# Kernel optimization log

Hardware: AMD Instinct MI355X
Metric: run time of the kernel (lower is better)

The kernel has to match this reference:

```python
"""Four-layer hybrid decoder trunk (causal).

Even layers: RMSNorm -> one combined input projection whose columns are split between
  mixer A (RWKV-7 time mixing, 8 heads x 64, data-dependent decay, generalised delta-rule
  matrix state) and mixer B (gMLP-style chunked spatial gating, 4 groups x 128 channels,
  causal 128x128 position mixing inside 128-position chunks) -> concat -> one output projection.
Odd layers: RMSNorm -> one combined input projection split between mixer C (Conformer
  convolution module: GLU -> causal depthwise conv width 31 -> LayerNorm -> swish) and
  mixer D (multi-scale causal pooling, 4 channel groups with trailing windows 2/4/8/16,
  pool(x) - x, per-group linear map, per-channel scale) -> concat -> one output projection.
Every layer: residual add, then RMSNorm -> SwiGLU FFN -> residual add. Final RMSNorm.

Input x: (BATCH, SEQ, D_MODEL) float32. Output: (BATCH, SEQ, D_MODEL).
"""
import jax, jax.numpy as jnp
from jax import lax

D_MODEL = 1024
BATCH = 16
SEQ = 4096
DEPTH = 4

N_EVEN = (DEPTH + 1) // 2
N_ODD = DEPTH // 2
A_W = D_MODEL // 2
A_HEAD_DIM = 64
A_HEADS = A_W // A_HEAD_DIM
W_LORA = 64
A_LORA = 64
G_LORA = 128
P_A = 3 * A_W + W_LORA + A_LORA + G_LORA
LNX_EPS = 64e-5
B_W = D_MODEL // 2
B_GROUPS = 4
B_GROUP_DIM = B_W // B_GROUPS
CHUNK = 128
P_EVEN = P_A + 2 * B_W
C_W = D_MODEL // 2
CONV_WIDTH = 31
D_W = D_MODEL // 2
POOL_WINDOWS = (2, 4, 8, 16)
POOL_GROUP_DIM = D_W // len(POOL_WINDOWS)
P_ODD = 2 * C_W + D_W
FFN_HIDDEN = ((8 * D_MODEL + 3 * 256 - 1) // (3 * 256)) * 256
RMS_EPS = 1e-5
LN_EPS = 1e-5


F32 = jnp.float32


def _rms_norm(x, g):
    x32 = x.astype(F32)
    y = x32 * lax.rsqrt(jnp.mean(jnp.square(x32), -1, keepdims=True) + RMS_EPS) * g
    return y.astype(x.dtype)


def _layer_norm(x, g, b):
    x32 = x.astype(F32)
    mu = jnp.mean(x32, -1, keepdims=True)
    var = jnp.mean(jnp.square(x32 - mu), -1, keepdims=True)
    return ((x32 - mu) * lax.rsqrt(var + LN_EPS) * g + b).astype(x.dtype)


def _rwkv7_scan(r, w, k, v, a, b):
    """All inputs (B, S, H, N) float32. State S: (B, H, N_v, N_k).
    S_t = S_{t-1} diag(w_t) + (S_{t-1} a_t) b_t^T + v_t k_t^T ;  y_t = S_t r_t."""
    bsz, _, h, n = r.shape

    def step(state, inp):
        r_t, w_t, k_t, v_t, a_t, b_t = inp
        sa = jnp.einsum('bhvk,bhk->bhv', state, a_t)
        state = (state * w_t[:, :, None, :] + sa[..., None] * b_t[:, :, None, :]
                 + v_t[..., None] * k_t[:, :, None, :])
        y_t = jnp.einsum('bhvk,bhk->bhv', state, r_t)
        return state, y_t

    xs = tuple(jnp.swapaxes(t, 0, 1) for t in (r, w, k, v, a, b))
    s0 = jnp.zeros((bsz, h, n, n), F32)
    _, ys = lax.scan(step, s0, xs)
    return jnp.swapaxes(ys, 0, 1)


def _even_mixer(h, w_in, mu, w0, w_up, a0, a_up, g_up, k_k, k_a, r_k, lnx_g, lnx_b,
                bn_g, bn_b, sp_w, sp_b, w_out):
    bsz, s, _ = h.shape
    proj = h @ w_in
    pa, pb = proj[..., :P_A], proj[..., P_A:]
    shifted = jnp.pad(pa, ((0, 0), (1, 0), (0, 0)))[:, :s]
    pa = pa + (shifted - pa) * mu
    r, k, v, wd, ad, gd = jnp.split(
        pa, [A_W, 2 * A_W, 3 * A_W, 3 * A_W + W_LORA, 3 * A_W + W_LORA + A_LORA], axis=-1)
    w_log = -jax.nn.softplus(-(w0 + jnp.tanh(wd) @ w_up).astype(F32)) - 0.5
    decay = jnp.exp(-jnp.exp(w_log))
    a = jax.nn.sigmoid(a0 + ad @ a_up)
    g = jax.nn.sigmoid(gd) @ g_up
    heads = lambda t: t.reshape(bsz, s, A_HEADS, A_HEAD_DIM).astype(F32)
    kk = heads(k * k_k)
    kk = kk / jnp.maximum(jnp.sqrt(jnp.sum(kk * kk, -1, keepdims=True)), 1e-12)
    k = k * (1 + (a - 1) * k_a)
    rh, kh, vh, ah = heads(r), heads(k), heads(v), heads(a)
    y = _rwkv7_scan(rh, heads(decay), kh, vh, -kk, kk * ah)
    ym = jnp.mean(y, -1, keepdims=True)
    yv = jnp.mean(jnp.square(y - ym), -1, keepdims=True)
    y = ((y - ym) * lax.rsqrt(yv + LNX_EPS)).reshape(bsz, s, A_W) * lnx_g + lnx_b
    bonus = jnp.sum(rh * kh * r_k, -1, keepdims=True) * vh
    y_a = ((y + bonus.reshape(bsz, s, A_W)) * g).astype(h.dtype)
    gb = jax.nn.gelu(pb, approximate=False)
    u, z = gb[..., :B_W], gb[..., B_W:]
    z = _layer_norm(z, bn_g, bn_b)
    zc = z.reshape(bsz, s // CHUNK, CHUNK, B_GROUPS, B_GROUP_DIM)
    mask = jnp.tril(jnp.ones((CHUNK, CHUNK), sp_w.dtype))
    sz = jnp.einsum('gij,bcjgd->bcigd', sp_w * mask, zc) + jnp.transpose(sp_b)[:, :, None]
    y_b = (u * sz.reshape(bsz, s, B_W)).astype(h.dtype)
    return jnp.concatenate([y_a, y_b], axis=-1) @ w_out


def _odd_mixer(h, w_in, conv_w, conv_b, cn_g, cn_b, pool_w, pool_scale, w_out):
    bsz, s, _ = h.shape
    proj = h @ w_in
    cv, cg, d = jnp.split(proj, [C_W, 2 * C_W], axis=-1)
    glu = cv * jax.nn.sigmoid(cg)
    conv = lax.conv_general_dilated(
        glu, conv_w[:, None, :].astype(glu.dtype), window_strides=(1,),
        padding=[(CONV_WIDTH - 1, 0)], dimension_numbers=('NWC', 'WIO', 'NWC'),
        feature_group_count=C_W) + conv_b
    y_c = jax.nn.silu(_layer_norm(conv, cn_g, cn_b))
    d32 = d.astype(F32)
    cs = jnp.cumsum(d32, axis=1)
    t_idx = jnp.arange(s)
    outs = []
    for gi, win in enumerate(POOL_WINDOWS):
        lo, hi = gi * POOL_GROUP_DIM, (gi + 1) * POOL_GROUP_DIM
        c = cs[:, :, lo:hi]
        c_full = jnp.pad(c, ((0, 0), (win, 0), (0, 0)))
        total = c_full[:, win:] - c_full[:, :s]
        count = jnp.minimum(t_idx + 1, win).astype(F32)
        outs.append(total / count[None, :, None] - d32[:, :, lo:hi])
    pooled = jnp.stack(outs, axis=2).astype(h.dtype)
    y_d = jnp.einsum('bsgi,gio->bsgo', pooled, pool_w).reshape(bsz, s, D_W) * pool_scale
    return jnp.concatenate([y_c, y_d.astype(h.dtype)], axis=-1) @ w_out


def _swiglu(h, w_gate, w_up, w_down):
    return (jax.nn.silu(h @ w_gate) * (h @ w_up)) @ w_down


def setup_inputs(seed: int = 0) -> dict:
    key = jax.random.key(seed)
    keys = jax.random.split(key, 40)
    ctr = [0]

    def nk():
        ctr[0] += 1
        return keys[ctr[0] - 1]

    def nrm(shape, scale):
        return jax.random.normal(nk(), shape, F32) * scale

    def unif(shape, lo, hi):
        return jax.random.uniform(nk(), shape, F32, lo, hi)

    NE, NO, D = N_EVEN, N_ODD, D_MODEL
    return {
        "x": nrm((BATCH, SEQ, D), 1.0),
        "mix_norm_g": 1.0 + nrm((DEPTH, D), 0.02),
        "ffn_norm_g": 1.0 + nrm((DEPTH, D), 0.02),
        "final_norm_g": 1.0 + nrm((D,), 0.02),
        "ev_w_in": nrm((NE, D, P_EVEN), D ** -0.5),
        "ev_shift_mu": unif((NE, P_A), 0.0, 1.0),
        "ev_w0": unif((NE, A_W), -6.5, -1.5),
        "ev_w_up": nrm((NE, W_LORA, A_W), 0.5 * W_LORA ** -0.5),
        "ev_a0": nrm((NE, A_W), 0.1),
        "ev_a_up": nrm((NE, A_LORA, A_W), A_LORA ** -0.5),
        "ev_g_up": nrm((NE, G_LORA, A_W), G_LORA ** -0.5),
        "ev_k_k": 0.85 + nrm((NE, A_W), 0.02),
        "ev_k_a": 1.0 + nrm((NE, A_W), 0.02),
        "ev_r_k": nrm((NE, A_HEADS, A_HEAD_DIM), 0.1),
        "ev_lnx_g": 1.0 + nrm((NE, A_W), 0.02),
        "ev_lnx_b": nrm((NE, A_W), 0.02),
        "ev_bnorm_g": 1.0 + nrm((NE, B_W), 0.02),
        "ev_bnorm_b": nrm((NE, B_W), 0.02),
        "ev_spatial_w": nrm((NE, B_GROUPS, CHUNK, CHUNK), CHUNK ** -0.5),
        "ev_spatial_b": 1.0 + nrm((NE, B_GROUPS, CHUNK), 0.1),
        "ev_w_out": nrm((NE, D, D), D ** -0.5),
        "od_w_in": nrm((NO, D, P_ODD), D ** -0.5),
        "od_conv_w": nrm((NO, CONV_WIDTH, C_W), CONV_WIDTH ** -0.5),
        "od_conv_b": nrm((NO, C_W), 0.02),
        "od_cnorm_g": 1.0 + nrm((NO, C_W), 0.02),
        "od_cnorm_b": nrm((NO, C_W), 0.02),
        "od_pool_w": nrm((NO, len(POOL_WINDOWS), POOL_GROUP_DIM, POOL_GROUP_DIM), POOL_GROUP_DIM ** -0.5),
        "od_pool_scale": 1.0 + nrm((NO, D_W), 0.1),
        "od_w_out": nrm((NO, D, D), D ** -0.5),
        "ffn_w_gate": nrm((DEPTH, D, FFN_HIDDEN), D ** -0.5),
        "ffn_w_up": nrm((DEPTH, D, FFN_HIDDEN), D ** -0.5),
        "ffn_w_down": nrm((DEPTH, FFN_HIDDEN, D), FFN_HIDDEN ** -0.5),
    }


def reference(x, mix_norm_g, ffn_norm_g, final_norm_g,
              ev_w_in, ev_shift_mu, ev_w0, ev_w_up, ev_a0, ev_a_up, ev_g_up,
              ev_k_k, ev_k_a, ev_r_k, ev_lnx_g, ev_lnx_b, ev_bnorm_g, ev_bnorm_b,
              ev_spatial_w, ev_spatial_b, ev_w_out,
              od_w_in, od_conv_w, od_conv_b, od_cnorm_g, od_cnorm_b,
              od_pool_w, od_pool_scale, od_w_out,
              ffn_w_gate, ffn_w_up, ffn_w_down):
    h = x
    for layer in range(DEPTH):
        i = layer // 2
        hn = _rms_norm(h, mix_norm_g[layer])
        if layer % 2 == 0:
            mix = _even_mixer(hn, ev_w_in[i], ev_shift_mu[i], ev_w0[i], ev_w_up[i],
                              ev_a0[i], ev_a_up[i], ev_g_up[i], ev_k_k[i], ev_k_a[i],
                              ev_r_k[i], ev_lnx_g[i], ev_lnx_b[i], ev_bnorm_g[i],
                              ev_bnorm_b[i], ev_spatial_w[i], ev_spatial_b[i], ev_w_out[i])
        else:
            mix = _odd_mixer(hn, od_w_in[i], od_conv_w[i], od_conv_b[i], od_cnorm_g[i],
                             od_cnorm_b[i], od_pool_w[i], od_pool_scale[i], od_w_out[i])
        h = h + mix.astype(h.dtype)
        ff = _swiglu(_rms_norm(h, ffn_norm_g[layer]), ffn_w_gate[layer], ffn_w_up[layer],
                     ffn_w_down[layer])
        h = h + ff.astype(h.dtype)
    return _rms_norm(h, final_norm_g)
```

## Files before the change

kernel.hip:

```cpp
#include <hip/hip_runtime.h>
#include <hip/hip_cooperative_groups.h>
#include <cstdio>
#include <cstdint>
namespace pg8 {
#define PG8_LAS __attribute__((address_space(3)))
typedef unsigned short bf16_t;
typedef short bf16x8 __attribute__((ext_vector_type(8)));
typedef float f32x4 __attribute__((ext_vector_type(4)));
typedef unsigned u32x4 __attribute__((ext_vector_type(4)));
constexpr int BM = 256, BK = 64, HALF = 128, HTB = HALF * BK * 2  , STAGE_BYTES = 8 * HTB, NXCD = 8, WGM = 8;

__host__ __device__ __forceinline__ int lds_byte(int r, int c) { const int st = (r >> 4) * 2 + (c >> 5), rr = r & 15, cc = c & 31, ob = rr * 64 + cc * 2; return st * 1024 + (ob ^ (((ob >> 9) & 1) << 5)); }
__host__ __device__ __forceinline__ void stage_rc(int b, int& R, int& C) { const int st = b / 1024, sb = b % 1024, swz = sb ^ (((sb >> 9) & 1) << 5); R = (st >> 1) * 16 + swz / 64; C = (st & 1) * 32 + (swz % 64) / 2; }
__host__ __device__ __forceinline__ int perm32(int rho) { const int n = rho >> 4, i = rho & 15; return 8 * (i >> 2) + 4 * n + (i & 3); }

struct Unit { int pm, pn; };
struct Gemm { const bf16_t* A; const bf16_t* Bt; int M, N, K; };

struct StaticOrder {
    int nM, nN, nwg, G, c;
    __host__ __device__ void init(int M, int N, int G_, int c_) { nM = M / BM; nN = N / BM; nwg = nM * nN; G = G_; c = c_; }
    __host__ __device__ bool next(int i, Unit& u) const {
        const long L = (long)i * G + c; if (L >= nwg) return false;
        int wgid = (int)L; { const int q = nwg / NXCD, r = nwg % NXCD, xcd = wgid % NXCD, off = wgid / NXCD; wgid = (xcd < r ? xcd * (q + 1) : r * (q + 1) + (xcd - r) * q) + off; }
        const int nig = WGM * nN, gid = wgid / nig, fm = gid * WGM, gsz = (nM - fm) < WGM ? (nM - fm) : WGM;
        u.pm = fm + ((wgid % nig) % gsz); u.pn = (wgid % nig) / gsz; return true;
    }
    __device__ __forceinline__ void a_ready(const Unit&) const {}
    __device__ __forceinline__ void done(const Unit&) const {}
};

__device__ __forceinline__ unsigned cvt_pk_bf16(float lo, float hi) { unsigned r; asm volatile("v_cvt_pk_bf16_f32 %0, %1, %2" : "=v"(r) : "v"(lo), "v"(hi)); return r; }
typedef float f32x2 __attribute__((ext_vector_type(2)));
__device__ __forceinline__ f32x2 gelu_pk(f32x2 v) {
    const f32x2 av = __builtin_elementwise_abs(v), d = av * 0.2316418882f + 1.0f;
    f32x2 t; t.x = __builtin_amdgcn_rcpf(d.x); t.y = __builtin_amdgcn_rcpf(d.y);
    f32x2 q = t * 0.5307027145f + (-0.7265760135f); q = q * t + 0.7107068705f; q = q * t + (-0.142248368f); q = q * t + 0.127414796f; q = q * t;
    const f32x2 s = (v * v) * (-0.72134752044f);
    f32x2 e; e.x = __builtin_amdgcn_exp2f(s.x); e.y = __builtin_amdgcn_exp2f(s.y);
    const f32x2 m = v * (q * e), r = v - m;
    f32x2 o; o.x = v.x < 0.f ? m.x : r.x; o.y = v.y < 0.f ? m.y : r.y; return o;
}

struct EpiProj {
    static constexpr bool PERM = true, AFTER_DRAIN = false;
    bf16_t* O; int ldc; int gelu_from;
    __device__ __forceinline__ void operator()(const f32x4 (&acc)[2][2][4][2], const Unit& u, int wr, int wc, int fr, int fq) const {
        const int row0 = u.pm * BM + wr * 64 + fr; const int col0 = u.pn * BM + wc * 32 + 8 * fq; const bool act = u.pn >= gelu_from;
#pragma unroll
        for (int ai = 0; ai < 2; ++ai)
#pragma unroll
            for (int m = 0; m < 4; ++m) { bf16_t* rowp = O + (size_t)(row0 + ai * HALF + m * 16) * ldc + col0;
#pragma unroll
                for (int bj = 0; bj < 2; ++bj) { f32x4 v0 = acc[ai][bj][m][0], v1 = acc[ai][bj][m][1];
                    if (act) { f32x2 a = gelu_pk((f32x2){v0[0], v0[1]}), b = gelu_pk((f32x2){v0[2], v0[3]}), c = gelu_pk((f32x2){v1[0], v1[1]}), d = gelu_pk((f32x2){v1[2], v1[3]});
                        v0 = (f32x4){a.x, a.y, b.x, b.y}; v1 = (f32x4){c.x, c.y, d.x, d.y}; }
                    u32x4 w; w.x = cvt_pk_bf16(v0[0], v0[1]); w.y = cvt_pk_bf16(v0[2], v0[3]); w.z = cvt_pk_bf16(v1[0], v1[1]); w.w = cvt_pk_bf16(v1[2], v1[3]);
                    *(u32x4*)(rowp + bj * HALF) = w; } }
    }
};
template <bool BASE_F32> struct EpiResT {
    static constexpr bool PERM = true, AFTER_DRAIN = false;
    const float* basef; const bf16_t* baseh; bf16_t* hout; int ldc;
    __device__ __forceinline__ void operator()(const f32x4 (&acc)[2][2][4][2], const Unit& u, int wr, int wc, int fr, int fq) const {
        const int row0 = u.pm * BM + wr * 64 + fr, col0 = u.pn * BM + wc * 32 + 8 * fq;
#pragma unroll
        for (int ai = 0; ai < 2; ++ai)
#pragma unroll
            for (int mp = 0; mp < 2; ++mp) {
                if constexpr (BASE_F32) {
                    f32x4 bs[2][2][2];
#pragma unroll
                    for (int mm = 0; mm < 2; ++mm)
#pragma unroll
                        for (int bj = 0; bj < 2; ++bj)
#pragma unroll
                            for (int n = 0; n < 2; ++n) bs[mm][bj][n] = *(const f32x4*)(basef + (size_t)(row0 + ai * HALF + (2 * mp + mm) * 16) * ldc + col0 + bj * HALF + n * 4);
#pragma unroll
                    for (int mm = 0; mm < 2; ++mm)
#pragma unroll
                        for (int bj = 0; bj < 2; ++bj) { const int m = 2 * mp + mm; const f32x4 h0 = bs[mm][bj][0] + acc[ai][bj][m][0], h1 = bs[mm][bj][1] + acc[ai][bj][m][1];
                            u32x4 w; w.x = cvt_pk_bf16(h0[0], h0[1]); w.y = cvt_pk_bf16(h0[2], h0[3]); w.z = cvt_pk_bf16(h1[0], h1[1]); w.w = cvt_pk_bf16(h1[2], h1[3]);
                            *(u32x4*)(hout + (size_t)(row0 + ai * HALF + m * 16) * ldc + col0 + bj * HALF) = w; }
                } else {
                    u32x4 bs[2][2];
#pragma unroll
                    for (int mm = 0; mm < 2; ++mm)
#pragma unroll
                        for (int bj = 0; bj < 2; ++bj) bs[mm][bj] = *(const u32x4*)(baseh + (size_t)(row0 + ai * HALF + (2 * mp + mm) * 16) * ldc + col0 + bj * HALF);
#pragma unroll
                    for (int mm = 0; mm < 2; ++mm)
#pragma unroll
                        for (int bj = 0; bj < 2; ++bj) { const int m = 2 * mp + mm; const u32x4 q = bs[mm][bj]; const f32x4 a0 = acc[ai][bj][m][0], a1 = acc[ai][bj][m][1];
                            u32x4 w;
                            w.x = cvt_pk_bf16(__builtin_bit_cast(float, q.x << 16) + a0[0], __builtin_bit_cast(float, q.x & 0xffff0000u) + a0[1]);
                            w.y = cvt_pk_bf16(__builtin_bit_cast(float, q.y << 16) + a0[2], __builtin_bit_cast(float, q.y & 0xffff0000u) + a0[3]);
                            w.z = cvt_pk_bf16(__builtin_bit_cast(float, q.z << 16) + a1[0], __builtin_bit_cast(float, q.z & 0xffff0000u) + a1[1]);
                            w.w = cvt_pk_bf16(__builtin_bit_cast(float, q.w << 16) + a1[2], __builtin_bit_cast(float, q.w & 0xffff0000u) + a1[3]);
                            *(u32x4*)(hout + (size_t)(row0 + ai * HALF + m * 16) * ldc + col0 + bj * HALF) = w; }
                }
                asm volatile("" ::: "memory"); }
    }
};
template <bool BASE_F32, bool FINAL> struct EpiResX {
    static constexpr bool PERM = true, AFTER_DRAIN = false;
    const float* basef; const bf16_t* baseh; bf16_t* hout; bf16_t* hn; float* outf; const float* gain; int ldc;
    unsigned* xbuf; unsigned* cnt; unsigned target; PG8_LAS unsigned char* lds;
    __device__ __forceinline__ void operator()(f32x4 (&acc)[2][2][4][2], const Unit& u, int wr, int wc, int fr_, int fq_) const {
        int fr = fr_, fq = fq_; asm volatile("" : "+v"(fr), "+v"(fq));
        const int lane = fq * 16 + fr, wid = wr * 4 + wc, tid = wid * 64 + lane;
        PG8_LAS float* P = (PG8_LAS float*)(lds + 131072); PG8_LAS float* S = (PG8_LAS float*)(lds + 131072 + 4096);
        const int row0 = u.pm * BM + wr * 64 + fr, col0 = u.pn * BM + wc * 32 + 8 * fq;
        if constexpr (BASE_F32) {
#pragma unroll
            for (int ai = 0; ai < 2; ++ai)
#pragma unroll
                for (int mp = 0; mp < 2; ++mp) { f32x4 bsf[2][2][2];
#pragma unroll
                    for (int mm = 0; mm < 2; ++mm)
#pragma unroll
                        for (int bj = 0; bj < 2; ++bj) { const size_t off = (size_t)(row0 + ai * HALF + (2 * mp + mm) * 16) * ldc + col0 + bj * HALF; bsf[mm][bj][0] = *(const f32x4*)(basef + off); bsf[mm][bj][1] = *(const f32x4*)(basef + off + 4); }
#pragma unroll
                    for (int mm = 0; mm < 2; ++mm)
#pragma unroll
                        for (int bj = 0; bj < 2; ++bj) { const int m = 2 * mp + mm; acc[ai][bj][m][0] += bsf[mm][bj][0]; acc[ai][bj][m][1] += bsf[mm][bj][1]; }
                    asm volatile("" ::: "memory"); }
        } else {
#pragma unroll
            for (int ai = 0; ai < 2; ++ai) { u32x4 bsh[4][2];
#pragma unroll
                for (int m = 0; m < 4; ++m)
#pragma unroll
                    for (int bj = 0; bj < 2; ++bj) bsh[m][bj] = *(const u32x4*)(baseh + (size_t)(row0 + ai * HALF + m * 16) * ldc + col0 + bj * HALF);
#pragma unroll
                for (int m = 0; m < 4; ++m)
#pragma unroll
                    for (int bj = 0; bj < 2; ++bj) { const u32x4 q = bsh[m][bj];
                        acc[ai][bj][m][0] += (f32x4){__builtin_bit_cast(float, q.x << 16), __builtin_bit_cast(float, q.x & 0xffff0000u), __builtin_bit_cast(float, q.y << 16), __builtin_bit_cast(float, q.y & 0xffff0000u)};
                        acc[ai][bj][m][1] += (f32x4){__builtin_bit_cast(float, q.z << 16), __builtin_bit_cast(float, q.z & 0xffff0000u), __builtin_bit_cast(float, q.w << 16), __builtin_bit_cast(float, q.w & 0xffff0000u)}; }
                asm volatile("" ::: "memory"); }
        }
#pragma unroll
        for (int ai = 0; ai < 2; ++ai)
#pragma unroll
            for (int m = 0; m < 4; ++m) { float ss = 0.f;
#pragma unroll
                for (int bj = 0; bj < 2; ++bj) { const f32x4 h0 = acc[ai][bj][m][0], h1 = acc[ai][bj][m][1];
                    ss += ((h0[0] * h0[0] + h0[1] * h0[1]) + (h0[2] * h0[2] + h0[3] * h0[3])) + ((h1[0] * h1[0] + h1[1] * h1[1]) + (h1[2] * h1[2] + h1[3] * h1[3])); }
                ss += __builtin_bit_cast(float, __builtin_amdgcn_ds_bpermute((lane ^ 16) << 2, __builtin_bit_cast(int, ss)));
                ss += __builtin_bit_cast(float, __builtin_amdgcn_ds_bpermute((lane ^ 32) << 2, __builtin_bit_cast(int, ss)));
                if (fq == 0) P[(ai * HALF + wr * 64 + m * 16 + fr) * 4 + wc] = ss; }
        asm volatile("s_waitcnt lgkmcnt(0)" ::: "memory"); __builtin_amdgcn_s_barrier(); asm volatile("" ::: "memory");
        if (wid < 4) {
            const f32x4 p = *(const PG8_LAS f32x4*)(P + tid * 4); const float bs = (p[0] + p[1]) + (p[2] + p[3]);
            __hip_atomic_store(xbuf + ((size_t)(u.pm * BM + tid) * 4 + u.pn), __builtin_bit_cast(unsigned, bs), __ATOMIC_RELAXED, __HIP_MEMORY_SCOPE_AGENT);
            asm volatile("s_waitcnt vmcnt(0)" ::: "memory");
            if (lane == 0) __hip_atomic_fetch_add(cnt + 64 * u.pm, 1u, __ATOMIC_RELAXED, __HIP_MEMORY_SCOPE_AGENT);
        }
        if (wid == 0) {
            unsigned spins = 0;
            while ((unsigned)__builtin_amdgcn_readfirstlane((int)__hip_atomic_load(cnt + 64 * u.pm, __ATOMIC_RELAXED, __HIP_MEMORY_SCOPE_AGENT)) < target) { __builtin_amdgcn_s_sleep(1); if (++spins > (1u << 21)) break; }
        }
        asm volatile("s_waitcnt vmcnt(0) lgkmcnt(0)" ::: "memory"); __builtin_amdgcn_s_barrier(); asm volatile("" ::: "memory");
        if (wid < 4) {
            const unsigned* slot = xbuf + (size_t)(u.pm * BM + tid) * 4; float s = 0.f;
#pragma unroll
            for (int q = 0; q < 4; ++q) s += __builtin_bit_cast(float, __hip_atomic_load(slot + q, __ATOMIC_RELAXED, __HIP_MEMORY_SCOPE_AGENT));
            S[tid] = __builtin_amdgcn_rsqf(s * (1.0f / 1024.0f) + 1e-5f);
        }
        asm volatile("s_waitcnt vmcnt(0) lgkmcnt(0)" ::: "memory"); __builtin_amdgcn_s_barrier(); asm volatile("" ::: "memory");
        asm volatile("" : "+v"(fr), "+v"(fq));
        const int row0b = u.pm * BM + wr * 64 + fr, col0b = u.pn * BM + wc * 32 + 8 * fq;
        f32x4 gv[2][2];
#pragma unroll
        for (int bj = 0; bj < 2; ++bj) { gv[bj][0] = *(const f32x4*)(gain + col0b + bj * HALF); gv[bj][1] = *(const f32x4*)(gain + col0b + bj * HALF + 4); }
#pragma unroll
        for (int ai = 0; ai < 2; ++ai)
#pragma unroll
            for (int m = 0; m < 4; ++m) { const float r = S[ai * HALF + wr * 64 + m * 16 + fr]; const size_t off = (size_t)(row0b + ai * HALF + m * 16) * ldc + col0b;
#pragma unroll
                for (int bj = 0; bj < 2; ++bj) { const f32x4 h0 = acc[ai][bj][m][0], h1 = acc[ai][bj][m][1]; const f32x4 v0 = h0 * r * gv[bj][0], v1 = h1 * r * gv[bj][1];
                    if constexpr (!FINAL) { u32x4 w; w.x = cvt_pk_bf16(h0[0], h0[1]); w.y = cvt_pk_bf16(h0[2], h0[3]); w.z = cvt_pk_bf16(h1[0], h1[1]); w.w = cvt_pk_bf16(h1[2], h1[3]); *(u32x4*)(hout + off + bj * HALF) = w; }
                    if constexpr (FINAL) { *(f32x4*)(outf + off + bj * HALF) = v0; *(f32x4*)(outf + off + bj * HALF + 4) = v1; }
                    else { u32x4 w; w.x = cvt_pk_bf16(v0[0], v0[1]); w.y = cvt_pk_bf16(v0[2], v0[3]); w.z = cvt_pk_bf16(v1[0], v1[1]); w.w = cvt_pk_bf16(v1[2], v1[3]);
                        *(u32x4*)(hn + off + bj * HALF) = w; } } }
    }
};
struct EpiSwiGLU {
    static constexpr bool PERM = true, AFTER_DRAIN = false;
    bf16_t* O; int ldc;
    __device__ __forceinline__ void operator()(const f32x4 (&acc)[2][2][4][2], const Unit& u, int wr, int wc, int fr, int fq) const {
        const int row0 = u.pm * BM + wr * 64 + fr; const int col0 = u.pn * HALF + wc * 32 + 8 * fq;
#pragma unroll
        for (int ai = 0; ai < 2; ++ai)
#pragma unroll
            for (int m = 0; m < 4; ++m) { bf16_t* rowp = O + (size_t)(row0 + ai * HALF + m * 16) * ldc + col0;
                float o[8];
#pragma unroll
                for (int n = 0; n < 2; ++n)
#pragma unroll
                    for (int j = 0; j < 4; ++j) { const float g = acc[ai][0][m][n][j], up = acc[ai][1][m][n][j];
                        o[n * 4 + j] = g * __builtin_amdgcn_rcpf(1.0f + __builtin_amdgcn_exp2f(-1.44269504f * g)) * up; }
                u32x4 w; w.x = cvt_pk_bf16(o[0], o[1]); w.y = cvt_pk_bf16(o[2], o[3]); w.z = cvt_pk_bf16(o[4], o[5]); w.w = cvt_pk_bf16(o[6], o[7]);
                *(u32x4*)rowp = w; }
    }
};
template <class Epi, class Sched, bool ALIGN_EPI = false, bool SP2 = false>
__device__ __forceinline__ void gemm_phase(PG8_LAS unsigned char* lds, const Gemm g, const Sched& S, const Epi& E) {
    int tid_ = threadIdx.x; asm volatile("" : "+v"(tid_)); const int tid = tid_, wid = __builtin_amdgcn_readfirstlane(tid >> 6), lane = tid & 63, wr = wid >> 2, wc = wid & 3, fr = lane & 15, fq = lane >> 4;
    const int K = g.K, nt = K / BK;
    unsigned voffA[2], voffB[2];
#pragma unroll
    for (int i = 0; i < 2; ++i) { int R, C; stage_rc(tid * 16 + i * 8192, R, C); const int Rb = Epi::PERM ? ((R & ~31) + perm32(R & 31)) : R;
        voffA[i] = (unsigned)(R * K + C) * 2u; voffB[i] = (unsigned)(Rb * K + C) * 2u; }
    const size_t kstep = (size_t)(BK * 2);
    const size_t hstep = (size_t)HALF * K * 2;
    const size_t tstep = 2 * hstep;
    const unsigned ldsw = (unsigned)wid * 1024u;
    const int aoff = lds_byte(wr * 64 + fr, fq * 8), boff = lds_byte(wc * 32 + fr, fq * 8);
#define PG8_SA(b, h) (((b) * 2 + (h)) * HTB)
#define PG8_SB(b, h) ((4 + (b) * 2 + (h)) * HTB)
#define PG8_STAGE(bufoff, gbase, voff) do { _Pragma("unroll") for (int _i = 0; _i < 2; ++_i) \
        __builtin_amdgcn_global_load_lds((const unsigned*)((const char*)(gbase) + (voff)[_i]), (PG8_LAS unsigned*)(lds + (bufoff) + ldsw + _i * 8192), 16, 0, 0); } while (0)
#define PG8_LDA(dst, b, h) do { _Pragma("unroll") for (int m = 0; m < 4; ++m) _Pragma("unroll") for (int k = 0; k < 2; ++k) dst[m][k] = *(const PG8_LAS bf16x8*)(lds + PG8_SA(b, h) + aoff + m * 2048 + k * 1024); } while (0)
#define PG8_LDB(dst, b, h) do { _Pragma("unroll") for (int n = 0; n < 2; ++n) _Pragma("unroll") for (int k = 0; k < 2; ++k) dst[n][k] = *(const PG8_LAS bf16x8*)(lds + PG8_SB(b, h) + boff + n * 2048 + k * 1024); } while (0)
#define PG8_MMA(ai, bj, At, Bt) do { __builtin_amdgcn_s_setprio(1); _Pragma("unroll") for (int m = 0; m < 4; ++m) _Pragma("unroll") for (int n = 0; n < 2; ++n) _Pragma("unroll") for (int k = 0; k < 2; ++k) \
        acc[ai][bj][m][n] = __builtin_amdgcn_mfma_f32_16x16x32_bf16(Bt[n][k], At[m][k], acc[ai][bj][m][n], 0, 0, 0); __builtin_amdgcn_s_setprio(0); } while (0)
#define PG8_WAIT_V(n) asm volatile("s_waitcnt vmcnt(" #n ")" ::: "memory")
#define PG8_WAIT_L(n) asm volatile("s_waitcnt lgkmcnt(" #n ")" ::: "memory")
#define PG8_BAR __builtin_amdgcn_s_barrier()
#define PG8_SCHED __builtin_amdgcn_sched_barrier(0)
    Unit cur, nxt; int ui = 0;
    if (!S.next(0, cur)) return;
    f32x4 acc[2][2][4][2];
#pragma unroll
    for (int a = 0; a < 2; ++a)
#pragma unroll
        for (int b = 0; b < 2; ++b)
#pragma unroll
            for (int m = 0; m < 4; ++m)
#pragma unroll
                for (int n = 0; n < 2; ++n) acc[a][b][m][n] = (f32x4){0.f, 0.f, 0.f, 0.f};
    bf16x8 At[4][2], B0[2][2], B1[2][2];
    const char* cA = (const char*)g.A + (size_t)cur.pm * tstep; const char* cB = (const char*)g.Bt + (size_t)cur.pn * tstep;
    S.a_ready(cur);
    if constexpr (SP2) {
        PG8_STAGE(PG8_SB(0, 0), cB, voffB); PG8_STAGE(PG8_SB(0, 1), cB + hstep, voffB); PG8_STAGE(PG8_SA(0, 0), cA, voffA); PG8_STAGE(PG8_SA(0, 1), cA + hstep, voffA);
        if (wr == 1) PG8_BAR;
        PG8_WAIT_V(2); PG8_BAR;
        PG8_STAGE(PG8_SB(1, 0), cB + kstep, voffB); PG8_STAGE(PG8_SA(1, 0), cA + kstep, voffA); PG8_STAGE(PG8_SB(1, 1), cB + hstep + kstep, voffB);
        PG8_WAIT_V(6); PG8_BAR;
    } else {
        PG8_STAGE(PG8_SB(0, 0), cB, voffB); PG8_STAGE(PG8_SA(0, 0), cA, voffA); PG8_STAGE(PG8_SB(0, 1), cB + hstep, voffB); PG8_STAGE(PG8_SA(0, 1), cA + hstep, voffA);
        if (wr == 1) PG8_BAR;
        PG8_WAIT_V(4); PG8_BAR;
        PG8_STAGE(PG8_SB(1, 0), cB + kstep, voffB); PG8_STAGE(PG8_SA(1, 0), cA + kstep, voffA); PG8_STAGE(PG8_SB(1, 1), cB + hstep + kstep, voffB);
        PG8_WAIT_V(6); PG8_BAR;
    }
    for (;;) {
        const bool has_next = S.next(ui + 1, nxt);
        const char* nA = has_next ? (const char*)g.A + (size_t)nxt.pm * tstep : cA; const char* nB = has_next ? (const char*)g.Bt + (size_t)nxt.pn * tstep : cB;
        for (int t = 0; t < nt; t += 2) {
            const bool last = (t == nt - 2);
            const char* a1 = cA + (size_t)(t + 1) * kstep;
            const char* a2 = last ? nA : cA + (size_t)(t + 2) * kstep; const char* b2 = last ? nB : cB + (size_t)(t + 2) * kstep;
            const char* a3 = a2 + kstep; const char* b3 = b2 + kstep;
            if (last && has_next) S.a_ready(nxt);
            if constexpr (SP2) {
            PG8_LDB(B0, 0, 0); PG8_LDB(B1, 0, 1); PG8_SCHED; PG8_LDA(At, 0, 0); PG8_STAGE(PG8_SA(1, 1), a1 + hstep, voffA);
            PG8_WAIT_V(8); PG8_WAIT_L(0); PG8_BAR; PG8_MMA(0, 0, At, B0); PG8_MMA(0, 1, At, B1); PG8_BAR; PG8_SCHED;
            PG8_LDA(At, 0, 1); PG8_STAGE(PG8_SB(0, 0), b2, voffB); PG8_STAGE(PG8_SB(0, 1), b2 + hstep, voffB); PG8_STAGE(PG8_SA(0, 0), a2, voffA);
            PG8_WAIT_V(8); PG8_WAIT_L(0); PG8_BAR; PG8_MMA(1, 0, At, B0); PG8_MMA(1, 1, At, B1); PG8_BAR; PG8_SCHED;
            PG8_LDB(B0, 1, 0); PG8_LDB(B1, 1, 1); PG8_SCHED; PG8_LDA(At, 1, 0); PG8_STAGE(PG8_SA(0, 1), a2 + hstep, voffA);
            PG8_WAIT_V(8); PG8_WAIT_L(0); PG8_BAR; PG8_MMA(0, 0, At, B0); PG8_MMA(0, 1, At, B1); PG8_BAR; PG8_SCHED;
            PG8_LDA(At, 1, 1); PG8_STAGE(PG8_SB(1, 0), b3, voffB); PG8_STAGE(PG8_SB(1, 1), b3 + hstep, voffB); PG8_STAGE(PG8_SA(1, 0), a3, voffA);
            PG8_WAIT_V(8); PG8_WAIT_L(0); PG8_BAR; PG8_MMA(1, 0, At, B0); PG8_MMA(1, 1, At, B1); PG8_BAR; PG8_SCHED;
            } else {
            PG8_LDB(B0, 0, 0); PG8_SCHED; PG8_LDA(At, 0, 0); PG8_STAGE(PG8_SA(1, 1), a1 + hstep, voffA);
            PG8_WAIT_L(8); PG8_BAR; PG8_WAIT_L(0); PG8_MMA(0, 0, At, B0); PG8_BAR; PG8_SCHED;
            PG8_LDB(B1, 0, 1); PG8_STAGE(PG8_SB(0, 0), b2, voffB);
            PG8_BAR; PG8_WAIT_L(0); PG8_MMA(0, 1, At, B1); PG8_BAR;
            PG8_LDA(At, 0, 1); PG8_STAGE(PG8_SA(0, 0), a2, voffA);
            PG8_BAR; PG8_WAIT_L(0); PG8_MMA(1, 0, At, B0); PG8_BAR; PG8_SCHED;
            PG8_STAGE(PG8_SB(0, 1), b2 + hstep, voffB);
            PG8_WAIT_V(6); PG8_BAR; PG8_MMA(1, 1, At, B1); PG8_BAR;
            PG8_LDB(B0, 1, 0); PG8_SCHED; PG8_LDA(At, 1, 0); PG8_STAGE(PG8_SA(0, 1), a2 + hstep, voffA);
            PG8_WAIT_L(8); PG8_BAR; PG8_WAIT_L(0); PG8_MMA(0, 0, At, B0); PG8_BAR; PG8_SCHED;
            PG8_LDB(B1, 1, 1); PG8_STAGE(PG8_SB(1, 0), b3, voffB);
            PG8_BAR; PG8_WAIT_L(0); PG8_MMA(0, 1, At, B1); PG8_BAR;
            PG8_LDA(At, 1, 1); PG8_STAGE(PG8_SA(1, 0), a3, voffA);
            PG8_BAR; PG8_WAIT_L(0); PG8_MMA(1, 0, At, B0); PG8_BAR; PG8_SCHED;
            PG8_STAGE(PG8_SB(1, 1), b3 + hstep, voffB);
            PG8_WAIT_V(6); PG8_BAR; PG8_MMA(1, 1, At, B1); PG8_BAR;
            }
        }
        if constexpr (ALIGN_EPI) { if (wr == 0) PG8_BAR; }
        if constexpr (!Epi::AFTER_DRAIN) { E(acc, cur, wr, wc, fr, fq); S.done(cur); }
        if (!has_next) break;
#pragma unroll
        for (int a = 0; a < 2; ++a)
#pragma unroll
            for (int b = 0; b < 2; ++b)
#pragma unroll
                for (int m = 0; m < 4; ++m)
#pragma unroll
                    for (int n = 0; n < 2; ++n) acc[a][b][m][n] = (f32x4){0.f, 0.f, 0.f, 0.f};
        cur = nxt; cA = nA; cB = nB; ++ui;
        if constexpr (ALIGN_EPI) { if (wr == 1) PG8_BAR; }
    }
    PG8_WAIT_V(0);
    if constexpr (!ALIGN_EPI) { if (wr == 0) PG8_BAR; }
    PG8_BAR;
    if constexpr (Epi::AFTER_DRAIN) { E.fused(acc, cur, wr, wc, fr, fq, lds, wid, lane); S.done(cur); }
#undef PG8_SA
#undef PG8_SB
#undef PG8_STAGE
#undef PG8_LDA
#undef PG8_LDB
#undef PG8_MMA
#undef PG8_WAIT_V
#undef PG8_WAIT_L
#undef PG8_BAR
#undef PG8_SCHED
}
}

namespace cg = cooperative_groups;
#define LAS __attribute__((address_space(3)))
typedef unsigned short bf16;
typedef float f32x4 __attribute__((ext_vector_type(4)));
typedef float f32x2 __attribute__((ext_vector_type(2)));
typedef short bf16x8 __attribute__((ext_vector_type(8)));
typedef unsigned u32x4 __attribute__((ext_vector_type(4)));
typedef unsigned u32x2 __attribute__((ext_vector_type(2)));

constexpr int NT = 65536, DM = 1024, SEQ = 4096, NB = 16, DEPTH = 4;
constexpr int P_EVEN = 2816, P_A = 1792, P_ODD = 1536, FF = 2816;
constexpr int NTHREADS = 512, NWAVES = 8;
constexpr int LDS_BYTES = 147456;
constexpr int XB_LDS_OFF = LDS_BYTES - 64;

constexpr size_t MiB = 1u << 20;
constexpr size_t WS_EVIN = 0;
constexpr size_t WS_ODIN = 11 * MiB;
constexpr size_t WS_WOUT = 17 * MiB;
constexpr size_t WS_GU   = 25 * MiB;
constexpr size_t WS_DN   = 69 * MiB;
constexpr size_t WS_SPW  = 91 * MiB;
constexpr size_t WS_GUPT = WS_SPW + 256 * 1024;
constexpr size_t WS_WUPT = WS_GUPT + 256 * 1024;
constexpr size_t WS_AUPT = WS_WUPT + 128 * 1024;
constexpr size_t WS_BON  = 92 * MiB;
constexpr size_t WS_HN   = 96 * MiB;
constexpr size_t WS_PROJ = 224 * MiB;
constexpr size_t WS_YCAT = 576 * MiB;
constexpr size_t WS_YS   = 704 * MiB;
constexpr size_t WS_H    = 832 * MiB;
constexpr size_t WS_CTL  = 960 * MiB;
constexpr size_t WS_CNT  = WS_CTL + 16384;
constexpr size_t WS_XB   = WS_CTL + 262144;
constexpr size_t WS_END  = 963 * MiB;

struct Args { const float* in[32]; float* out; unsigned char* ws; };

__device__ __forceinline__ unsigned f2bf(float f) { unsigned u = __builtin_bit_cast(unsigned, f); return (u + 0x7fffu + ((u >> 16) & 1u)) >> 16; }
__device__ __forceinline__ unsigned pk2(float lo, float hi) { unsigned r; asm volatile("v_cvt_pk_bf16_f32 %0, %1, %2" : "=v"(r) : "v"(lo), "v"(hi)); return r; }
__device__ __forceinline__ float bflo(unsigned w) { return __builtin_bit_cast(float, w << 16); }
__device__ __forceinline__ float bfhi(unsigned w) { return __builtin_bit_cast(float, w & 0xffff0000u); }
__device__ __forceinline__ float bf1(bf16 b) { return __builtin_bit_cast(float, ((unsigned)b) << 16); }
__device__ __forceinline__ float sigmoidf_(float x) { return __builtin_amdgcn_rcpf(1.0f + __builtin_amdgcn_exp2f(-1.44269504f * x)); }

template <int CTRL> __device__ __forceinline__ float dppf(float x) { const int v = __builtin_bit_cast(int, x); return __builtin_bit_cast(float, __builtin_amdgcn_update_dpp(v, v, CTRL, 0xF, 0xF, true)); }
__device__ __forceinline__ float sum8(float x)  { x += dppf<0xB1>(x); x += dppf<0x4E>(x); x += dppf<0x141>(x); return x; }
__device__ __forceinline__ float sum16(float x) { x += dppf<0xB1>(x); x += dppf<0x4E>(x); x += dppf<0x141>(x); x += dppf<0x140>(x); return x; }
__device__ __forceinline__ float rdl(float x, int l) { return __builtin_bit_cast(float, __builtin_amdgcn_readlane(__builtin_bit_cast(int, x), l)); }
__device__ __forceinline__ float wave_sum(float v) { v = sum16(v); return (rdl(v, 0) + rdl(v, 16)) + (rdl(v, 32) + rdl(v, 48)); }
__device__ __forceinline__ float shx(float v, int lane, int o) { return __builtin_bit_cast(float, __builtin_amdgcn_ds_bpermute((lane ^ o) << 2, __builtin_bit_cast(int, v))); }
#define LDS_WAIT() asm volatile("s_waitcnt lgkmcnt(0)" ::: "memory")

__device__ __forceinline__ void transpose_item(const float* W, int ldw, int k0, int n0, bf16* WT, int ldt, int drow0, LAS float* scr, int lane) {
#pragma unroll 8
    for (int i = 0; i < 32; ++i) { const int kk = 2 * i + (lane >> 5); scr[kk * 33 + (lane & 31)] = W[(size_t)(k0 + kk) * ldw + n0 + (lane & 31)]; }
    LDS_WAIT(); asm volatile("" ::: "memory");
    const int c = lane & 7;
#pragma unroll
    for (int j = 0; j < 4; ++j) { const int n = (lane >> 3) + 8 * j; const LAS float* s = scr + (8 * c) * 33 + n;
        u32x4 o; o.x = pk2(s[0 * 33], s[1 * 33]); o.y = pk2(s[2 * 33], s[3 * 33]); o.z = pk2(s[4 * 33], s[5 * 33]); o.w = pk2(s[6 * 33], s[7 * 33]);
        *(u32x4*)(WT + (size_t)(drow0 + n) * ldt + k0 + 8 * c) = o; }
    LDS_WAIT(); asm volatile("" ::: "memory");
}

__device__ __forceinline__ void prep_phase(const Args& a, LAS unsigned char* lds) {
    int tid_ = threadIdx.x; asm volatile("" : "+v"(tid_)); const int tid = tid_, lane = tid & 63, wave = tid >> 6;
    LAS float* scr = (LAS float*)(lds + wave * 8704);
    const int gw = blockIdx.x * NWAVES + wave, NGW = gridDim.x * NWAVES;
    unsigned char* ws = a.ws;
    constexpr int I_EVIN = 16 * 88, I_ODIN = 16 * 48, I_EVO = 16 * 32, I_ODO = 8 * 32, I_GU = 16 * 88, I_DN = 44 * 32, I_LW = 16, I_LG = 32;
    constexpr int NITEMS = 2 * I_EVIN + 2 * I_ODIN + 2 * I_EVO + 2 * I_ODO + 8 * I_GU + 4 * I_DN + 4 * I_LW + 2 * I_LG;
    for (int it = gw; it < NITEMS; it += NGW) {
        int r = it;
        if (r < 2 * I_EVIN) { const int i = r / I_EVIN; r %= I_EVIN; const int kb = r / 88, nb = r % 88;
            transpose_item(a.in[4] + (size_t)i * DM * P_EVEN, P_EVEN, kb * 64, nb * 32, (bf16*)(ws + WS_EVIN) + (size_t)i * P_EVEN * DM, DM, nb * 32, scr, lane); continue; } r -= 2 * I_EVIN;
        if (r < 2 * I_ODIN) { const int i = r / I_ODIN; r %= I_ODIN; const int kb = r / 48, nb = r % 48;
            transpose_item(a.in[21] + (size_t)i * DM * P_ODD, P_ODD, kb * 64, nb * 32, (bf16*)(ws + WS_ODIN) + (size_t)i * P_ODD * DM, DM, nb * 32, scr, lane); continue; } r -= 2 * I_ODIN;
        if (r < 2 * I_EVO) { const int i = r / I_EVO; r %= I_EVO; const int kb = r / 32, nb = r % 32;
            transpose_item(a.in[20] + (size_t)i * DM * DM, DM, kb * 64, nb * 32, (bf16*)(ws + WS_WOUT) + (size_t)(2 * i) * DM * DM, DM, nb * 32, scr, lane); continue; } r -= 2 * I_EVO;
        if (r < 2 * I_ODO) { const int i = r / I_ODO; r %= I_ODO; const int kb = r / 32, nb = r % 32;
            transpose_item(a.in[28] + (size_t)i * DM * DM, DM, kb * 64, nb * 32, (bf16*)(ws + WS_WOUT) + (size_t)(2 * i + 1) * DM * DM, DM, nb * 32, scr, lane); continue; } r -= 2 * I_ODO;
        if (r < 8 * I_GU) { const int l = r / (2 * I_GU); r %= 2 * I_GU; const int up = r / I_GU; r %= I_GU; const int kb = r / 88, nb = r % 88; const int n0 = nb * 32;
            transpose_item((up ? a.in[30] : a.in[29]) + (size_t)l * DM * FF, FF, kb * 64, n0, (bf16*)(ws + WS_GU) + (size_t)l * 2 * FF * DM, DM, (n0 >> 7) * 256 + (n0 & 127) + up * 128, scr, lane); continue; } r -= 8 * I_GU;
        if (r < 4 * I_DN) { const int l = r / I_DN; r %= I_DN; const int kb = r / 32, nb = r % 32;
            transpose_item(a.in[31] + (size_t)l * FF * DM, DM, kb * 64, nb * 32, (bf16*)(ws + WS_DN) + (size_t)l * DM * FF, FF, nb * 32, scr, lane); continue; } r -= 4 * I_DN;
        if (r < 4 * I_LW) { const int which = r / (2 * I_LW); r %= 2 * I_LW; const int i = r / I_LW; const int nb = r % I_LW;
            transpose_item((which ? a.in[9] : a.in[7]) + (size_t)i * 64 * 512, 512, 0, nb * 32, (bf16*)(ws + (which ? WS_AUPT : WS_WUPT)) + (size_t)i * 512 * 64, 64, nb * 32, scr, lane); continue; } r -= 4 * I_LW;
        { const int i = r / I_LG; r %= I_LG; const int kb = r / 16, nb = r % 16;
            transpose_item(a.in[10] + (size_t)i * 128 * 512, 512, kb * 64, nb * 32, (bf16*)(ws + WS_GUPT) + (size_t)i * 512 * 128, 128, nb * 32, scr, lane); }
    }
    const int gt = blockIdx.x * NTHREADS + tid, NGT = gridDim.x * NTHREADS;
    for (int e = gt; e < 2 * 4 * 128 * 128; e += NGT) { const int j = e & 127, i = (e >> 7) & 127; const float v = (j <= i) ? a.in[18][e] : 0.f; ((bf16*)(ws + WS_SPW))[e] = (bf16)f2bf(v); }
    for (int e = gt; e < 2 * 1024 * 4 * 16; e += NGT) {
        const int o = e & 1023, ib = (e >> 10) & 15, g = (e >> 14) & 3, i = e >> 16;
        const float* pw = a.in[26] + ((size_t)(i * 4 + g) * 128 + ib * 8) * 128; const float* sc = a.in[27] + i * 512 + g * 128; const float* wo = a.in[28] + (size_t)i * DM * DM + (size_t)(512 + g * 128) * DM + o;
        float acc[8];
#pragma unroll
        for (int q = 0; q < 8; ++q) acc[q] = 0.f;
        for (int j = 0; j < 128; ++j) { const float wv = wo[(size_t)j * DM] * sc[j];
#pragma unroll
            for (int q = 0; q < 8; ++q) acc[q] += pw[q * 128 + j] * wv; }
        u32x4 w; w.x = pk2(acc[0], acc[1]); w.y = pk2(acc[2], acc[3]); w.z = pk2(acc[4], acc[5]); w.w = pk2(acc[6], acc[7]);
        *(u32x4*)((bf16*)(ws + WS_WOUT) + (size_t)(2 * i + 1) * DM * DM + (size_t)o * DM + 512 + g * 128 + ib * 8) = w;
    }
}

__device__ __forceinline__ void rmsnorm_phase(const float* __restrict__ xin, const bf16* __restrict__ hb, const float* __restrict__ g, bf16* __restrict__ hn, bf16* __restrict__ hstream) {
    int tid_ = threadIdx.x; asm volatile("" : "+v"(tid_)); const int lane = tid_ & 63, wave = tid_ >> 6; const int gw = blockIdx.x * NWAVES + wave, NGW = gridDim.x * NWAVES;
    f32x4 gv[4];
#pragma unroll
    for (int j = 0; j < 4; ++j) gv[j] = ((const f32x4*)g)[lane + 64 * j];
    if (xin) {
        for (int m = gw; m < NT; m += NGW) {
            f32x4 v[4]; float s = 0.f; const f32x4* xr = (const f32x4*)(xin + (size_t)m * DM) + lane;
#pragma unroll
            for (int j = 0; j < 4; ++j) v[j] = xr[64 * j];
#pragma unroll
            for (int j = 0; j < 4; ++j) s += (v[j].x * v[j].x + v[j].y * v[j].y) + (v[j].z * v[j].z + v[j].w * v[j].w);
            const float r = 1.0f / sqrtf(wave_sum(s) * (1.f / DM) + 1e-5f);
            u32x2* o8 = (u32x2*)(hn + (size_t)m * DM) + lane; u32x2* s8 = (u32x2*)(hstream + (size_t)m * DM) + lane;
#pragma unroll
            for (int j = 0; j < 4; ++j) { u32x2 w; w.x = pk2(v[j].x * r * gv[j].x, v[j].y * r * gv[j].y); w.y = pk2(v[j].z * r * gv[j].z, v[j].w * r * gv[j].w); o8[64 * j] = w;
                u32x2 q; q.x = pk2(v[j].x, v[j].y); q.y = pk2(v[j].z, v[j].w); s8[64 * j] = q; }
        }
    } else {
        for (int m = gw; m < NT; m += 4 * NGW) {
            u32x2 w[4][4];
#pragma unroll
            for (int q = 0; q < 4; ++q) { const u32x2* xr = (const u32x2*)(hb + (size_t)(m + q * NGW) * DM) + lane;
#pragma unroll
                for (int j = 0; j < 4; ++j) w[q][j] = (m + q * NGW < NT) ? xr[64 * j] : (u32x2){0u, 0u}; }
#pragma unroll
            for (int q = 0; q < 4; ++q) { f32x4 v[4]; float s = 0.f;
#pragma unroll
                for (int j = 0; j < 4; ++j) { v[j] = (f32x4){bflo(w[q][j].x), bfhi(w[q][j].x), bflo(w[q][j].y), bfhi(w[q][j].y)}; s += (v[j].x * v[j].x + v[j].y * v[j].y) + (v[j].z * v[j].z + v[j].w * v[j].w); }
                const float r = 1.0f / sqrtf(wave_sum(s) * (1.f / DM) + 1e-5f);
                u32x2* o8 = (u32x2*)(hn + (size_t)(m + q * NGW) * DM) + lane;
#pragma unroll
                for (int j = 0; j < 4; ++j) { u32x2 o; o.x = pk2(v[j].x * r * gv[j].x, v[j].y * r * gv[j].y); o.y = pk2(v[j].z * r * gv[j].z, v[j].w * r * gv[j].w); if (m + q * NGW < NT) o8[64 * j] = o; } }
        }
    }
}
__device__ __forceinline__ void final_norm_phase(const bf16* hb, float* out, const float* g) {
    int tid_ = threadIdx.x; asm volatile("" : "+v"(tid_)); const int lane = tid_ & 63, wave = tid_ >> 6; const int gw = blockIdx.x * NWAVES + wave, NGW = gridDim.x * NWAVES;
    f32x4 gv[4];
#pragma unroll
    for (int j = 0; j < 4; ++j) gv[j] = ((const f32x4*)g)[lane + 64 * j];
    for (int m = gw; m < NT; m += NGW) {
        const u32x2* xr = (const u32x2*)(hb + (size_t)m * DM) + lane; f32x4 v[4]; float s = 0.f;
#pragma unroll
        for (int j = 0; j < 4; ++j) { const u32x2 w = xr[64 * j]; v[j] = (f32x4){bflo(w.x), bfhi(w.x), bflo(w.y), bfhi(w.y)}; s += (v[j].x * v[j].x + v[j].y * v[j].y) + (v[j].z * v[j].z + v[j].w * v[j].w); }
        const float r = 1.0f / sqrtf(wave_sum(s) * (1.f / DM) + 1e-5f);
        f32x4* orow = (f32x4*)(out + (size_t)m * DM) + lane;
#pragma unroll
        for (int j = 0; j < 4; ++j) orow[64 * j] = v[j] * r * gv[j];
    }
}

constexpr int SC_L = 32;
constexpr int SB_R = 0, SB_W = 8192, SB_K = 16384, SB_V = 24576, SB_KK = 32768, SB_B = 40960, SB_SIZE = 49152;
constexpr int SC_KRAW = 2 * SB_SIZE;
constexpr int SC_TW = SC_KRAW + 8192, SC_AD = SC_TW + 32 * 144;
constexpr int SC_WUP = SC_AD + 32 * 144, SC_AUP = SC_WUP + 64 * 144;
constexpr int SC_Y = SC_AUP + 64 * 144;
constexpr int SC_BON = SC_Y + 2 * 4096;
constexpr int SC_CNT = SC_BON + 512;
static_assert(SC_CNT + 16 <= LDS_BYTES, "scan LDS");

#define LERP1(c, p, m) ((c) + ((p) - (c)) * (m))
struct StepVec { f32x4 kA, kB, wA, wB, bA, bB, cA, cB, rA, rB; float vv; };
__device__ __forceinline__ void unpack8(const u32x4 w, float (&x)[8]) { x[0] = bflo(w.x); x[1] = bfhi(w.x); x[2] = bflo(w.y); x[3] = bfhi(w.y); x[4] = bflo(w.z); x[5] = bfhi(w.z); x[6] = bflo(w.w); x[7] = bfhi(w.w); }

__device__ __forceinline__ void scan_phase(const Args& a, int li, LAS unsigned char* lds) {
    unsigned char* wsl = a.ws; asm volatile("" : "+s"(wsl));
    int tid_ = threadIdx.x; asm volatile("" : "+v"(tid_)); const int tid = tid_, lane = tid & 63, wave = __builtin_amdgcn_readfirstlane(tid >> 6);
    const bf16* proj = (const bf16*)(wsl + WS_PROJ); float* ys = (float*)(wsl + WS_YS); float* bong = (float*)(wsl + WS_BON);
    const float* mu = a.in[5] + li * P_A; const float* w0 = a.in[6] + li * 512; const float* a0 = a.in[8] + li * 512;
    const float* k_k = a.in[11] + li * 512; const float* k_a = a.in[12] + li * 512; const float* r_k = a.in[13] + li * 512;
    for (int unit = blockIdx.x; unit < 256; unit += gridDim.x) {
        const int half = unit & 1, bh = unit >> 1, h = bh & 7, b = bh >> 3;
        { const int row = tid >> 3, seg = tid & 7;
          *(LAS u32x4*)(lds + SC_WUP + row * 144 + seg * 16) = *(const u32x4*)((const bf16*)(wsl + WS_WUPT) + (size_t)li * 512 * 64 + (size_t)(64 * h + row) * 64 + seg * 8);
          *(LAS u32x4*)(lds + SC_AUP + row * 144 + seg * 16) = *(const u32x4*)((const bf16*)(wsl + WS_AUPT) + (size_t)li * 512 * 64 + (size_t)(64 * h + row) * 64 + seg * 8);
          if (tid == 0) *(LAS unsigned*)(lds + SC_CNT) = 0u; }
        __syncthreads();
        if (wave >= 4) {
            const int pw = wave - 4, tb = pw >> 1, jh = pw & 1, ptid = tid - 256;
            const int tl = lane >> 3, q8 = lane & 7; const int t1 = pw * 8 + tl;
            const int cR = 64 * h + 8 * q8, cK = 512 + cR, cV = 1024 + cR, cWD = 1536 + 8 * q8, cAD = 1600 + 8 * q8;
            const int n2 = lane & 15, q2 = lane >> 4; const int t2 = tb * 16 + n2;
            u32x4 cur[5], prv[5];
#define SC_FETCH(cc_) do { const int p0_ = (cc_) * SC_L; const bf16* projc = proj; asm volatile("" : "+s"(projc)); const bf16* rp = projc + ((size_t)b * SEQ + p0_ + t1) * P_EVEN; \
                cur[0] = *(const u32x4*)(rp + cR); cur[1] = *(const u32x4*)(rp + cK); cur[2] = *(const u32x4*)(rp + cV); cur[3] = *(const u32x4*)(rp + cWD); cur[4] = *(const u32x4*)(rp + cAD); \
                _Pragma("unroll") for (int g = 0; g < 5; ++g) prv[g] = (u32x4){0u, 0u, 0u, 0u}; \
                if (p0_ + t1 > 0) { const bf16* pp = rp - P_EVEN; prv[0] = *(const u32x4*)(pp + cR); prv[1] = *(const u32x4*)(pp + cK); prv[2] = *(const u32x4*)(pp + cV); prv[3] = *(const u32x4*)(pp + cWD); prv[4] = *(const u32x4*)(pp + cAD); } } while (0)
            SC_FETCH(0);
            for (int cc = 0; cc <= SEQ / SC_L; ++cc) {
                if (cc < SEQ / SC_L) {
                    const int bo = (cc & 1) * SB_SIZE; const int t = t1;
                    { float c8[8], p8[8], o[8], m8[8], kk8[8];
                        { const f32x4 m0_ = *(const f32x4*)(mu + cR), m1_ = *(const f32x4*)(mu + cR + 4); m8[0] = m0_.x; m8[1] = m0_.y; m8[2] = m0_.z; m8[3] = m0_.w; m8[4] = m1_.x; m8[5] = m1_.y; m8[6] = m1_.z; m8[7] = m1_.w; }
                        unpack8(cur[0], c8); unpack8(prv[0], p8);
#pragma unroll
                        for (int e = 0; e < 8; ++e) o[e] = LERP1(c8[e], p8[e], m8[e]);
                        *(LAS f32x4*)(lds + bo + SB_R + t * 256 + q8 * 32) = (f32x4){o[0], o[1], o[2], o[3]}; *(LAS f32x4*)(lds + bo + SB_R + t * 256 + q8 * 32 + 16) = (f32x4){o[4], o[5], o[6], o[7]};
                        { const f32x4 m0_ = *(const f32x4*)(mu + cV), m1_ = *(const f32x4*)(mu + cV + 4); m8[0] = m0_.x; m8[1] = m0_.y; m8[2] = m0_.z; m8[3] = m0_.w; m8[4] = m1_.x; m8[5] = m1_.y; m8[6] = m1_.z; m8[7] = m1_.w; }
                        unpack8(cur[2], c8); unpack8(prv[2], p8);
#pragma unroll
                        for (int e = 0; e < 8; ++e) o[e] = LERP1(c8[e], p8[e], m8[e]);
                        *(LAS f32x4*)(lds + bo + SB_V + t * 256 + q8 * 32) = (f32x4){o[0], o[1], o[2], o[3]}; *(LAS f32x4*)(lds + bo + SB_V + t * 256 + q8 * 32 + 16) = (f32x4){o[4], o[5], o[6], o[7]};
                        { const f32x4 m0_ = *(const f32x4*)(mu + cK), m1_ = *(const f32x4*)(mu + cK + 4); m8[0] = m0_.x; m8[1] = m0_.y; m8[2] = m0_.z; m8[3] = m0_.w; m8[4] = m1_.x; m8[5] = m1_.y; m8[6] = m1_.z; m8[7] = m1_.w; } { const f32x4 m0_ = *(const f32x4*)(k_k + cR), m1_ = *(const f32x4*)(k_k + cR + 4); kk8[0] = m0_.x; kk8[1] = m0_.y; kk8[2] = m0_.z; kk8[3] = m0_.w; kk8[4] = m1_.x; kk8[5] = m1_.y; kk8[6] = m1_.z; kk8[7] = m1_.w; }
                        unpack8(cur[1], c8); unpack8(prv[1], p8); float ss = 0.f;
#pragma unroll
                        for (int e = 0; e < 8; ++e) { o[e] = LERP1(c8[e], p8[e], m8[e]); c8[e] = o[e] * kk8[e]; ss += c8[e] * c8[e]; }
                        *(LAS f32x4*)(lds + SC_KRAW + t * 256 + q8 * 32) = (f32x4){o[0], o[1], o[2], o[3]}; *(LAS f32x4*)(lds + SC_KRAW + t * 256 + q8 * 32 + 16) = (f32x4){o[4], o[5], o[6], o[7]};
                        ss = sum8(ss); const float inv = 1.0f / fmaxf(sqrtf(ss), 1e-12f);
                        *(LAS f32x4*)(lds + bo + SB_KK + t * 256 + q8 * 32) = (f32x4){c8[0] * inv, c8[1] * inv, c8[2] * inv, c8[3] * inv}; *(LAS f32x4*)(lds + bo + SB_KK + t * 256 + q8 * 32 + 16) = (f32x4){c8[4] * inv, c8[5] * inv, c8[6] * inv, c8[7] * inv};
                        { const f32x4 m0_ = *(const f32x4*)(mu + cWD), m1_ = *(const f32x4*)(mu + cWD + 4); m8[0] = m0_.x; m8[1] = m0_.y; m8[2] = m0_.z; m8[3] = m0_.w; m8[4] = m1_.x; m8[5] = m1_.y; m8[6] = m1_.z; m8[7] = m1_.w; }
                        unpack8(cur[3], c8); unpack8(prv[3], p8);
#pragma unroll
                        for (int e = 0; e < 8; ++e) { const float xw = LERP1(c8[e], p8[e], m8[e]); o[e] = 1.0f - 2.0f * __builtin_amdgcn_rcpf(1.0f + __builtin_amdgcn_exp2f(2.88539008f * xw)); }
                        { u32x4 w; w.x = pk2(o[0], o[1]); w.y = pk2(o[2], o[3]); w.z = pk2(o[4], o[5]); w.w = pk2(o[6], o[7]); *(LAS u32x4*)(lds + SC_TW + t * 144 + q8 * 16) = w; }
                        { const f32x4 m0_ = *(const f32x4*)(mu + cAD), m1_ = *(const f32x4*)(mu + cAD + 4); m8[0] = m0_.x; m8[1] = m0_.y; m8[2] = m0_.z; m8[3] = m0_.w; m8[4] = m1_.x; m8[5] = m1_.y; m8[6] = m1_.z; m8[7] = m1_.w; }
                        unpack8(cur[4], c8); unpack8(prv[4], p8);
#pragma unroll
                        for (int e = 0; e < 8; ++e) o[e] = LERP1(c8[e], p8[e], m8[e]);
                        { u32x4 w; w.x = pk2(o[0], o[1]); w.y = pk2(o[2], o[3]); w.z = pk2(o[4], o[5]); w.w = pk2(o[6], o[7]); *(LAS u32x4*)(lds + SC_AD + t * 144 + q8 * 16) = w; } }
                    if (cc + 1 < SEQ / SC_L) SC_FETCH(cc + 1);
                    LDS_WAIT();
                    if (lane == 0) __hip_atomic_fetch_add((LAS unsigned*)(lds + SC_CNT), 1u, __ATOMIC_RELAXED, __HIP_MEMORY_SCOPE_WORKGROUP);
                    while (__hip_atomic_load((LAS unsigned*)(lds + SC_CNT), __ATOMIC_RELAXED, __HIP_MEMORY_SCOPE_WORKGROUP) < 4u * (unsigned)(cc + 1)) __builtin_amdgcn_s_sleep(1);
                    asm volatile("" ::: "memory");
                    float bp = 0.f;
#pragma unroll
                    for (int jbi = 0; jbi < 2; ++jbi) { const int jb = 2 * jh + jbi, j2 = jb * 16 + 4 * q2;
                        f32x4 accw = {0.f, 0.f, 0.f, 0.f}, acca = {0.f, 0.f, 0.f, 0.f};
#pragma unroll
                        for (int ks = 0; ks < 2; ++ks) {
                            const bf16x8 Aw = *(const LAS bf16x8*)(lds + SC_WUP + (jb * 16 + n2) * 144 + (8 * q2 + 32 * ks) * 2), Aa = *(const LAS bf16x8*)(lds + SC_AUP + (jb * 16 + n2) * 144 + (8 * q2 + 32 * ks) * 2);
                            const bf16x8 Bw = *(const LAS bf16x8*)(lds + SC_TW + t2 * 144 + (8 * q2 + 32 * ks) * 2), Ba = *(const LAS bf16x8*)(lds + SC_AD + t2 * 144 + (8 * q2 + 32 * ks) * 2);
                            accw = __builtin_amdgcn_mfma_f32_16x16x32_bf16(Aw, Bw, accw, 0, 0, 0); acca = __builtin_amdgcn_mfma_f32_16x16x32_bf16(Aa, Ba, acca, 0, 0, 0); }
                        const f32x4 w0v = *(const f32x4*)(w0 + 64 * h + j2), a0v = *(const f32x4*)(a0 + 64 * h + j2), kav = *(const f32x4*)(k_a + 64 * h + j2), rkv = *(const f32x4*)(r_k + 64 * h + j2);
                        const f32x4 kraw = *(const LAS f32x4*)(lds + SC_KRAW + t2 * 256 + j2 * 4), kkn = *(const LAS f32x4*)(lds + bo + SB_KK + t2 * 256 + j2 * 4), rr = *(const LAS f32x4*)(lds + bo + SB_R + t2 * 256 + j2 * 4);
                        f32x4 dec, bb, km;
#pragma unroll
                        for (int e = 0; e < 4; ++e) { const float wp = w0v[e] + accw[e]; dec[e] = __expf(-0.60653066f * sigmoidf_(wp));
                            const float av = sigmoidf_(a0v[e] + acca[e]); km[e] = kraw[e] * (1.0f + (av - 1.0f) * kav[e]); bb[e] = kkn[e] * av; bp += rr[e] * km[e] * rkv[e]; }
                        *(LAS f32x4*)(lds + bo + SB_W + t2 * 256 + j2 * 4) = dec; *(LAS f32x4*)(lds + bo + SB_B + t2 * 256 + j2 * 4) = bb; *(LAS f32x4*)(lds + bo + SB_K + t2 * 256 + j2 * 4) = km; }
                    bp += shx(bp, lane, 16); bp += shx(bp, lane, 32);
                    if (lane < 16) *(LAS float*)(lds + SC_BON + (cc & 1) * 256 + t2 * 8 + jh * 4) = bp;
                }
                if (cc >= 2) { const int pc = cc - 2; const size_t growp = (size_t)b * SEQ + pc * SC_L; const int t = ptid >> 3, seg = ptid & 7;
                    *(f32x4*)(ys + (growp + t) * 512 + 64 * h + 32 * half + 4 * seg) = *(const LAS f32x4*)(lds + SC_Y + (pc & 1) * 4096 + t * 128 + seg * 16); }
                if (cc >= 1 && half == 0 && ptid < 32) { const int pc = cc - 1; const f32x2 bq = *(const LAS f32x2*)(lds + SC_BON + (pc & 1) * 256 + ptid * 8);
                    bong[((size_t)b * SEQ + pc * SC_L + ptid) * 8 + h] = bq.x + bq.y; }
                __syncthreads();
            }
        } else {
            __builtin_amdgcn_s_setprio(3);
            const int rl = wave * 8 + (lane >> 3), cgp = lane & 7, rowg = half * 32 + rl;
            f32x2 s0 = {0.f, 0.f}, s1 = {0.f, 0.f}, s2 = {0.f, 0.f}, s3 = {0.f, 0.f};
            __syncthreads();
            for (int c = 0; c < SEQ / SC_L; ++c) {
                const int bo = (c & 1) * SB_SIZE; const LAS unsigned char* vb = lds + bo + cgp * 32; const LAS unsigned char* vrow = lds + bo + SB_V + rowg * 4;
#define SC_LOADV(V, t) do { V.kA = *(const LAS f32x4*)(vb + SB_KK + (t) * 256); V.kB = *(const LAS f32x4*)(vb + SB_KK + (t) * 256 + 16); V.wA = *(const LAS f32x4*)(vb + SB_W + (t) * 256); V.wB = *(const LAS f32x4*)(vb + SB_W + (t) * 256 + 16); \
        V.bA = *(const LAS f32x4*)(vb + SB_B + (t) * 256); V.bB = *(const LAS f32x4*)(vb + SB_B + (t) * 256 + 16); V.cA = *(const LAS f32x4*)(vb + SB_K + (t) * 256); V.cB = *(const LAS f32x4*)(vb + SB_K + (t) * 256 + 16); \
        V.rA = *(const LAS f32x4*)(vb + SB_R + (t) * 256); V.rB = *(const LAS f32x4*)(vb + SB_R + (t) * 256 + 16); V.vv = *(const LAS float*)(vrow + (t) * 256); } while (0)
#define SB_ __builtin_amdgcn_sched_barrier(0)
#define SC_LD1(L, f, OFF, tl) L.f = *(const LAS f32x4*)(vb + (OFF) + (tl) * 256)
#define SC_STEPF(C, L, tl, jprev) do { \
        const f32x2 vv2 = {C.vv, C.vv}; f32x2 p, vk0, vk1, vk2, vk3, t0, t1, t2, t3, q; float pa; \
        p = s0 * (f32x2){C.kA.x, C.kA.y}; SB_; vk0 = vv2 * (f32x2){C.cA.x, C.cA.y}; SB_; qprev += dppf<0xB1>(qprev); SB_; \
        p = __builtin_elementwise_fma(s1, (f32x2){C.kA.z, C.kA.w}, p); SB_; vk1 = vv2 * (f32x2){C.cA.z, C.cA.w}; SB_; qprev += dppf<0x4E>(qprev); SB_; \
        p = __builtin_elementwise_fma(s2, (f32x2){C.kB.x, C.kB.y}, p); SB_; vk2 = vv2 * (f32x2){C.cB.x, C.cB.y}; SB_; qprev += dppf<0x141>(qprev); SB_; \
        p = __builtin_elementwise_fma(s3, (f32x2){C.kB.z, C.kB.w}, p); SB_; vk3 = vv2 * (f32x2){C.cB.z, C.cB.w}; SB_; yk = (cgp == (jprev)) ? qprev : yk; SB_; \
        pa = p.x + p.y; SB_; \
        SC_LD1(L, kA, SB_KK, tl); SB_; SC_LD1(L, kB, SB_KK + 16, tl); SB_; pa += dppf<0xB1>(pa); SB_; \
        SC_LD1(L, wA, SB_W, tl); SB_; SC_LD1(L, wB, SB_W + 16, tl); SB_; pa += dppf<0x4E>(pa); SB_; \
        SC_LD1(L, bA, SB_B, tl); SB_; SC_LD1(L, bB, SB_B + 16, tl); SB_; pa += dppf<0x141>(pa); SB_; \
        { const float sa = -pa; const f32x2 sa2 = {sa, sa}; \
          t0 = __builtin_elementwise_fma(sa2, (f32x2){C.bA.x, C.bA.y}, vk0); SB_; t1 = __builtin_elementwise_fma(sa2, (f32x2){C.bA.z, C.bA.w}, vk1); SB_; \
          t2 = __builtin_elementwise_fma(sa2, (f32x2){C.bB.x, C.bB.y}, vk2); SB_; t3 = __builtin_elementwise_fma(sa2, (f32x2){C.bB.z, C.bB.w}, vk3); SB_; } \
        s0 = __builtin_elementwise_fma(s0, (f32x2){C.wA.x, C.wA.y}, t0); SB_; s1 = __builtin_elementwise_fma(s1, (f32x2){C.wA.z, C.wA.w}, t1); SB_; \
        s2 = __builtin_elementwise_fma(s2, (f32x2){C.wB.x, C.wB.y}, t2); SB_; s3 = __builtin_elementwise_fma(s3, (f32x2){C.wB.z, C.wB.w}, t3); SB_; \
        q = s0 * (f32x2){C.rA.x, C.rA.y}; SB_; SC_LD1(L, cA, SB_K, tl); SB_; \
        q = __builtin_elementwise_fma(s1, (f32x2){C.rA.z, C.rA.w}, q); SB_; SC_LD1(L, cB, SB_K + 16, tl); SB_; \
        q = __builtin_elementwise_fma(s2, (f32x2){C.rB.x, C.rB.y}, q); SB_; SC_LD1(L, rA, SB_R, tl); SB_; \
        q = __builtin_elementwise_fma(s3, (f32x2){C.rB.z, C.rB.w}, q); SB_; SC_LD1(L, rB, SB_R + 16, tl); SB_; L.vv = *(const LAS float*)(vrow + (tl) * 256); SB_; \
        qprev = q.x + q.y; SB_; } while (0)
                StepVec V0, V1, V2; SC_LOADV(V0, 0); SC_LOADV(V1, 1); float yk = 0.f, qprev = 0.f;
#pragma unroll
                for (int t = 0; t < 32; ++t) {
                    switch (t % 3) { case 0: SC_STEPF(V0, V2, (t + 2) & 31, (t + 7) & 7); break; case 1: SC_STEPF(V1, V0, (t + 2) & 31, (t + 7) & 7); break; default: SC_STEPF(V2, V1, (t + 2) & 31, (t + 7) & 7); break; }
                    if ((t & 7) == 0 && t > 0) { *(LAS float*)(lds + SC_Y + (c & 1) * 4096 + ((t - 8) + cgp) * 128 + rl * 4) = yk; }
                    SB_; }
                { const float y31 = sum8(qprev); yk = (cgp == 7) ? y31 : yk; *(LAS float*)(lds + SC_Y + (c & 1) * 4096 + (24 + cgp) * 128 + rl * 4) = yk; }
                __syncthreads();
            }
        }
        __builtin_amdgcn_s_setprio(0);
        if (wave >= 4) { const int pc = SEQ / SC_L - 1, ptid = tid - 256; const size_t growp = (size_t)b * SEQ + pc * SC_L; const int t = ptid >> 3, seg = ptid & 7;
            *(f32x4*)(ys + (growp + t) * 512 + 64 * h + 32 * half + 4 * seg) = *(const LAS f32x4*)(lds + SC_Y + (pc & 1) * 4096 + t * 128 + seg * 16); }
        __syncthreads();
    }
}

#define LERP4(cur, prv, m) (f32x4){ bflo(cur.x) + (bflo(prv.x) - bflo(cur.x)) * m.x, bfhi(cur.x) + (bfhi(prv.x) - bfhi(cur.x)) * m.y, bflo(cur.y) + (bflo(prv.y) - bflo(cur.y)) * m.z, bfhi(cur.y) + (bfhi(prv.y) - bfhi(cur.y)) * m.w }
constexpr int PZ_STAT = 0, PZ_ZT = 1024, PZ_WM = PZ_ZT + 128 * 272, PZ_SG = PZ_WM + 128 * 272;
static_assert(PZ_SG + 128 * 272 <= LDS_BYTES, "post LDS");

__device__ __forceinline__ void post_phase(const Args& a, int li, LAS unsigned char* lds) {
    unsigned char* wsl = a.ws; asm volatile("" : "+s"(wsl));
    int tid_ = threadIdx.x; asm volatile("" : "+v"(tid_)); const int tid = tid_, lane = tid & 63, wave = __builtin_amdgcn_readfirstlane(tid >> 6);
    const bf16* proj = (const bf16*)(wsl + WS_PROJ); const float* ys = (const float*)(wsl + WS_YS); const float* bong = (const float*)(wsl + WS_BON);
    bf16* ycat = (bf16*)(wsl + WS_YCAT);
    const float* mu = a.in[5] + li * P_A; const float* lnx_g = a.in[14] + li * 512; const float* lnx_b = a.in[15] + li * 512;
    const float* bn_g = a.in[16] + li * 512; const float* bn_b = a.in[17] + li * 512; const float* sp_b = a.in[19] + li * 512;
    const bf16* spw = (const bf16*)(wsl + WS_SPW) + (size_t)li * 4 * 128 * 128; const bf16* gupt = (const bf16*)(wsl + WS_GUPT) + (size_t)li * 512 * 128;
    const int n16 = lane & 15, q4 = lane >> 4;
    for (int unit = blockIdx.x; unit < NT / 128; unit += gridDim.x) {
        const size_t t0 = (size_t)unit * 128; const int p0 = (int)(t0 & (SEQ - 1));
        { u32x4 zw[16];
#pragma unroll
          for (int r = 0; r < 16; ++r) zw[r] = *(const u32x4*)(proj + (t0 + wave * 16 + r) * P_EVEN + 2304 + 8 * lane);
#pragma unroll
          for (int r = 0; r < 16; ++r) { const int t = wave * 16 + r; const u32x4 w = zw[r];
            const float x0 = bflo(w.x), x1 = bfhi(w.x), x2 = bflo(w.y), x3 = bfhi(w.y), x4 = bflo(w.z), x5 = bfhi(w.z), x6 = bflo(w.w), x7 = bfhi(w.w);
            float s = ((x0 + x1) + (x2 + x3)) + ((x4 + x5) + (x6 + x7)), qq = ((x0 * x0 + x1 * x1) + (x2 * x2 + x3 * x3)) + ((x4 * x4 + x5 * x5) + (x6 * x6 + x7 * x7));
            s = wave_sum(s); qq = wave_sum(qq); const float mean = s * (1.f / 512.f), var = fmaxf(qq * (1.f / 512.f) - mean * mean, 0.f);
            if (lane == 0) *(LAS f32x2*)(lds + PZ_STAT + t * 8) = (f32x2){mean, 1.0f / sqrtf(var + 1e-5f)}; } }
        { const int t = tid >> 2, seg = tid & 3; const bf16* rp = proj + (t0 + t) * P_EVEN + 1664 + 32 * seg; const bool hasprev = (p0 + t) > 0;
#pragma unroll
          for (int v = 0; v < 4; ++v) { const u32x4 cw = *(const u32x4*)(rp + 8 * v); u32x4 pw = {0u, 0u, 0u, 0u}; if (hasprev) pw = *(const u32x4*)(rp - P_EVEN + 8 * v);
              const f32x4 m0 = *(const f32x4*)(mu + 1664 + 32 * seg + 8 * v), m1 = *(const f32x4*)(mu + 1664 + 32 * seg + 8 * v + 4);
              float x[8] = { bflo(cw.x), bfhi(cw.x), bflo(cw.y), bfhi(cw.y), bflo(cw.z), bfhi(cw.z), bflo(cw.w), bfhi(cw.w) };
              const float p[8] = { bflo(pw.x), bfhi(pw.x), bflo(pw.y), bfhi(pw.y), bflo(pw.z), bfhi(pw.z), bflo(pw.w), bfhi(pw.w) };
              const float mm[8] = { m0.x, m0.y, m0.z, m0.w, m1.x, m1.y, m1.z, m1.w };
#pragma unroll
              for (int e = 0; e < 8; ++e) x[e] = sigmoidf_(x[e] + (p[e] - x[e]) * mm[e]);
              u32x4 o; o.x = pk2(x[0], x[1]); o.y = pk2(x[2], x[3]); o.z = pk2(x[4], x[5]); o.w = pk2(x[6], x[7]);
              *(LAS u32x4*)(lds + PZ_SG + t * 272 + (32 * seg + 8 * v) * 2) = o; } }
        __syncthreads();
        for (int g = 0; g < 4; ++g) {
            { const int cp = tid & 63, tp = tid >> 6; const int c0 = 128 * g + 2 * cp; const float g0 = bn_g[c0], g1 = bn_g[c0 + 1], b0 = bn_b[c0], b1 = bn_b[c0 + 1];
              unsigned wa_[8], wb_[8];
#pragma unroll
              for (int it = 0; it < 8; ++it) { const int tt = tp + 8 * it; wa_[it] = *(const unsigned*)(proj + (t0 + 2 * tt) * P_EVEN + 2304 + c0); wb_[it] = *(const unsigned*)(proj + (t0 + 2 * tt + 1) * P_EVEN + 2304 + c0); }
#pragma unroll
              for (int it = 0; it < 8; ++it) { const int tt = tp + 8 * it; const unsigned wa = wa_[it], wb = wb_[it];
                  const f32x2 sa = *(const LAS f32x2*)(lds + PZ_STAT + (2 * tt) * 8), sb = *(const LAS f32x2*)(lds + PZ_STAT + (2 * tt + 1) * 8);
                  const float za0 = (bflo(wa) - sa.x) * sa.y * g0 + b0, za1 = (bfhi(wa) - sa.x) * sa.y * g1 + b1, zb0 = (bflo(wb) - sb.x) * sb.y * g0 + b0, zb1 = (bfhi(wb) - sb.x) * sb.y * g1 + b1;
                  *(LAS unsigned*)(lds + PZ_ZT + (2 * cp) * 272 + (2 * tt) * 2) = pk2(za0, zb0); *(LAS unsigned*)(lds + PZ_ZT + (2 * cp + 1) * 272 + (2 * tt) * 2) = pk2(za1, zb1); } }
            { const int i = tid >> 2, seg = tid & 3; const bf16* src = spw + (size_t)(g * 128 + i) * 128 + 32 * seg;
#pragma unroll
              for (int v = 0; v < 4; ++v) *(LAS u32x4*)(lds + PZ_WM + i * 272 + (32 * seg + 8 * v) * 2) = *(const u32x4*)(src + 8 * v); }
            __syncthreads();
            { const int db = wave; bf16x8 Af[4];
#pragma unroll
              for (int kk = 0; kk < 4; ++kk) Af[kk] = *(const LAS bf16x8*)(lds + PZ_ZT + (16 * db + n16) * 272 + (32 * kk + 8 * q4) * 2);
              u32x2 uws[8]; float biases[8];
#pragma unroll
              for (int ib = 0; ib < 8; ++ib) { const int i = 16 * ib + n16; uws[ib] = *(const u32x2*)(proj + (t0 + i) * P_EVEN + 1792 + 128 * g + 16 * db + 4 * q4); biases[ib] = sp_b[g * 128 + i]; }
#pragma unroll
              for (int ib = 0; ib < 8; ++ib) { f32x4 acc = {0.f, 0.f, 0.f, 0.f};
#pragma unroll
                  for (int kk = 0; kk < 4; ++kk) if (32 * kk <= 16 * ib + 15) { const bf16x8 Bf = *(const LAS bf16x8*)(lds + PZ_WM + (16 * ib + n16) * 272 + (32 * kk + 8 * q4) * 2);
                      acc = __builtin_amdgcn_mfma_f32_16x16x32_bf16(Af[kk], Bf, acc, 0, 0, 0); }
                  const int i = 16 * ib + n16, c = 128 * g + 16 * db + 4 * q4; const float bias = biases[ib];
                  const u32x2 uw = uws[ib];
                  u32x2 o; o.x = pk2(bflo(uw.x) * (acc[0] + bias), bfhi(uw.x) * (acc[1] + bias)); o.y = pk2(bflo(uw.y) * (acc[2] + bias), bfhi(uw.y) * (acc[3] + bias));
                  *(u32x2*)(ycat + (t0 + i) * DM + 512 + c) = o; } }
            __syncthreads();
        }
        { const int h = wave; bf16x8 Ag[4][4];
#pragma unroll
          for (int cb = 0; cb < 4; ++cb)
#pragma unroll
              for (int kk = 0; kk < 4; ++kk) Ag[cb][kk] = *(const bf16x8*)(gupt + (size_t)(64 * h + 16 * cb + n16) * 128 + 32 * kk + 8 * q4);
          for (int tb = 0; tb < 8; ++tb) {
              f32x4 G[4];
#pragma unroll
              for (int cb = 0; cb < 4; ++cb) G[cb] = (f32x4){0.f, 0.f, 0.f, 0.f};
#pragma unroll
              for (int kk = 0; kk < 4; ++kk) { const bf16x8 Bf = *(const LAS bf16x8*)(lds + PZ_SG + (16 * tb + n16) * 272 + (32 * kk + 8 * q4) * 2);
#pragma unroll
                  for (int cb = 0; cb < 4; ++cb) G[cb] = __builtin_amdgcn_mfma_f32_16x16x32_bf16(Ag[cb][kk], Bf, G[cb], 0, 0, 0); }
              const int tl = 16 * tb + n16; const size_t tt = t0 + tl; const bool hasprev = (p0 + tl) > 0;
              f32x4 y[4]; float s = 0.f;
#pragma unroll
              for (int cb = 0; cb < 4; ++cb) { y[cb] = *(const f32x4*)(ys + tt * 512 + 64 * h + 16 * cb + 4 * q4); s += (y[cb].x + y[cb].y) + (y[cb].z + y[cb].w); }
              s += shx(s, lane, 16); s += shx(s, lane, 32); const float mean = s * (1.f / 64.f); float qq = 0.f;
#pragma unroll
              for (int cb = 0; cb < 4; ++cb) { y[cb] = y[cb] - mean; qq += (y[cb].x * y[cb].x + y[cb].y * y[cb].y) + (y[cb].z * y[cb].z + y[cb].w * y[cb].w); }
              qq += shx(qq, lane, 16); qq += shx(qq, lane, 32); const float rstd = 1.0f / sqrtf(qq * (1.f / 64.f) + 64e-5f);
              const float bon = bong[tt * 8 + h];
#pragma unroll
              for (int cb = 0; cb < 4; ++cb) { const int c = 64 * h + 16 * cb + 4 * q4;
                  const u32x2 cv = *(const u32x2*)(proj + tt * P_EVEN + 1024 + c); u32x2 pv = {0u, 0u}; if (hasprev) pv = *(const u32x2*)(proj + (tt - 1) * P_EVEN + 1024 + c);
                  const f32x4 m = *(const f32x4*)(mu + 1024 + c), lg = *(const f32x4*)(lnx_g + c), lb = *(const f32x4*)(lnx_b + c);
                  const f32x4 v4 = LERP4(cv, pv, m);
                  const f32x4 o = ((y[cb] * rstd) * lg + lb + v4 * bon) * G[cb];
                  u32x2 w; w.x = pk2(o.x, o.y); w.y = pk2(o.z, o.w); *(u32x2*)(ycat + tt * DM + c) = w; }
          } }
        __syncthreads();
    }
}

constexpr int OM_GL = 0, OM_CV = 62 * 1024;
static_assert(OM_CV + 32 * 2048 <= LDS_BYTES, "odd LDS");
template <int WIN> __device__ __forceinline__ void pool_rows(const bf16* proj, bf16* ycat, size_t t0, int p0, int c) {
    float x[47];
#pragma unroll
    for (int i = 0; i < 47; ++i) { const int p = p0 - 15 + i; x[i] = (i >= 16 - WIN) ? ((p >= 0) ? bf1(proj[(t0 - 15 + i) * P_ODD + 1024 + c]) : 0.f) : 0.f; }
#pragma unroll
    for (int t = 0; t < 32; ++t) { float s = 0.f;
#pragma unroll
        for (int k = 0; k < WIN; ++k) s += x[15 + t - k];
        const int p = p0 + t; const float cnt = (float)((p + 1 < WIN) ? p + 1 : WIN);
        ycat[(t0 + t) * DM + 512 + c] = (bf16)f2bf(s / cnt - x[15 + t]); }
}
__device__ __forceinline__ void oddmix_phase(const Args& a, int li, LAS unsigned char* lds) {
    unsigned char* wsl = a.ws; asm volatile("" : "+s"(wsl));
    int tid_ = threadIdx.x; asm volatile("" : "+v"(tid_)); const int tid = tid_, lane = tid & 63, wave = __builtin_amdgcn_readfirstlane(tid >> 6);
    const bf16* proj = (const bf16*)(wsl + WS_PROJ); bf16* ycat = (bf16*)(wsl + WS_YCAT);
    const float* conv_w = a.in[22] + li * 31 * 512; const float* conv_b = a.in[23] + li * 512; const float* cn_g = a.in[24] + li * 512; const float* cn_b = a.in[25] + li * 512;
    float cw[31];
#pragma unroll
    for (int k = 0; k < 31; ++k) cw[k] = conv_w[k * 512 + tid];
    const float cb = conv_b[tid];
    f32x4 g0 = *(const f32x4*)(cn_g + 8 * lane), g1 = *(const f32x4*)(cn_g + 8 * lane + 4), b0 = *(const f32x4*)(cn_b + 8 * lane), b1 = *(const f32x4*)(cn_b + 8 * lane + 4);
    for (int unit = blockIdx.x; unit < NT / 32; unit += gridDim.x) {
        const size_t t0 = (size_t)unit * 32; const int p0 = (int)(t0 & (SEQ - 1));
        { u32x4 gv_[8], gg_[8];
#pragma unroll
          for (int it = 0; it < 8; ++it) { const int task = tid + it * NTHREADS; const int rr = task >> 6, seg = task & 63; const int p = p0 - 30 + rr; gv_[it] = (u32x4){0u, 0u, 0u, 0u}; gg_[it] = (u32x4){0u, 0u, 0u, 0u};
              if (task < 62 * 64 && p >= 0) { const bf16* rp = proj + (t0 + rr - 30) * P_ODD + 8 * seg; gv_[it] = *(const u32x4*)rp; gg_[it] = *(const u32x4*)(rp + 512); } }
#pragma unroll
          for (int it = 0; it < 8; ++it) { const int task = tid + it * NTHREADS; const int rr = task >> 6, seg = task & 63; const u32x4 v = gv_[it], gt = gg_[it]; u32x4 o;
              o.x = pk2(bflo(v.x) * sigmoidf_(bflo(gt.x)), bfhi(v.x) * sigmoidf_(bfhi(gt.x))); o.y = pk2(bflo(v.y) * sigmoidf_(bflo(gt.y)), bfhi(v.y) * sigmoidf_(bfhi(gt.y)));
              o.z = pk2(bflo(v.z) * sigmoidf_(bflo(gt.z)), bfhi(v.z) * sigmoidf_(bfhi(gt.z))); o.w = pk2(bflo(v.w) * sigmoidf_(bflo(gt.w)), bfhi(v.w) * sigmoidf_(bfhi(gt.w)));
              if (task < 62 * 64) *(LAS u32x4*)(lds + OM_GL + rr * 1024 + seg * 16) = o; } }
        __syncthreads();
#pragma unroll 1
        for (int ob = 0; ob < 4; ++ob) { float xin[38];
#pragma unroll
            for (int i = 0; i < 38; ++i) xin[i] = bf1(*(const LAS bf16*)(lds + OM_GL + (ob * 8 + i) * 1024 + tid * 2));
#pragma unroll
            for (int t = 0; t < 8; ++t) { float acc = cb;
#pragma unroll
                for (int k = 0; k < 31; ++k) acc += cw[k] * xin[t + k];
                *(LAS float*)(lds + OM_CV + (ob * 8 + t) * 2048 + tid * 4) = acc; } }
        __syncthreads();
#pragma unroll 1
        for (int r = 0; r < 4; ++r) { const int t = wave * 4 + r; f32x4 v0 = *(const LAS f32x4*)(lds + OM_CV + t * 2048 + lane * 32), v1 = *(const LAS f32x4*)(lds + OM_CV + t * 2048 + lane * 32 + 16);
            float s = ((v0.x + v0.y) + (v0.z + v0.w)) + ((v1.x + v1.y) + (v1.z + v1.w)); s = wave_sum(s); const float mean = s * (1.f / 512.f);
            v0 = v0 - mean; v1 = v1 - mean; float qq = ((v0.x * v0.x + v0.y * v0.y) + (v0.z * v0.z + v0.w * v0.w)) + ((v1.x * v1.x + v1.y * v1.y) + (v1.z * v1.z + v1.w * v1.w));
            qq = wave_sum(qq); const float rstd = 1.0f / sqrtf(qq * (1.f / 512.f) + 1e-5f);
            v0 = v0 * rstd * g0 + b0; v1 = v1 * rstd * g1 + b1;
            u32x4 o; o.x = pk2(v0.x * sigmoidf_(v0.x), v0.y * sigmoidf_(v0.y)); o.y = pk2(v0.z * sigmoidf_(v0.z), v0.w * sigmoidf_(v0.w));
            o.z = pk2(v1.x * sigmoidf_(v1.x), v1.y * sigmoidf_(v1.y)); o.w = pk2(v1.z * sigmoidf_(v1.z), v1.w * sigmoidf_(v1.w));
            *(u32x4*)(ycat + (t0 + t) * DM + 8 * lane) = o; }
        { const int gi = wave >> 1;
          if (gi == 0) pool_rows<2>(proj, ycat, t0, p0, tid); else if (gi == 1) pool_rows<4>(proj, ycat, t0, p0, tid); else if (gi == 2) pool_rows<8>(proj, ycat, t0, p0, tid); else pool_rows<16>(proj, ycat, t0, p0, tid); }
    }
    __syncthreads();
}

#define REPEAT(n) _Pragma("unroll 1") for (int rep_ = 0; rep_ < (n); ++rep_)
#define REP_SYNC 1
#define REP_PREP 1
typedef __attribute__((address_space(1))) unsigned gu32;
#define XB_TMO      128
#define XB_XCNT(j)  (256  + 64 * (j))
#define XB_XSUB(j)  (1280 + 64 * (j))
#define XB_XGEN(j)  (2304 + 64 * (j))
#define XB_TOP      3328
#define XB_TOPGEN   3392
#define XCD_BAR_WORDS 3456
#define XB_SPIN_CAP (1u << 18)

__device__ __forceinline__ unsigned xb_ld(unsigned* p)              { return __hip_atomic_load(p, __ATOMIC_RELAXED, __HIP_MEMORY_SCOPE_AGENT); }
__device__ __forceinline__ unsigned xb_add(unsigned* p, unsigned v) { return __hip_atomic_fetch_add(p, v, __ATOMIC_RELAXED, __HIP_MEMORY_SCOPE_AGENT); }
__device__ __forceinline__ unsigned xb_xcc_id() { return (unsigned)__builtin_amdgcn_s_getreg((3 << 11) | 20) & 0xFu; }
#define XB_SPIN(cond, bar) do { unsigned _sp = 0; while (cond) { __builtin_amdgcn_s_sleep(1); \
    if ((++_sp & 255u) == 0u) { if (xb_ld(&(bar)[XB_TMO])) break; if (_sp > XB_SPIN_CAP) { atomicAdd(&(bar)[XB_TMO], 1u); break; } } } } while (0)

struct XcdBarrier {
    unsigned* bar; unsigned x;
    volatile LAS unsigned* st;
};

__device__ __forceinline__ XcdBarrier xcd_barrier_post(unsigned* bar, volatile LAS unsigned* st) {
    XcdBarrier b; b.bar = bar; b.x = xb_xcc_id(); b.st = st;
    if (threadIdx.x == 0) (void)xb_add(&bar[XB_XCNT(b.x)], 1u);
    return b;
}
__device__ __forceinline__ void xcd_barrier_complete(unsigned* bar, unsigned x, unsigned& nloc, unsigned& nx) {
    const unsigned G = gridDim.x * gridDim.y * gridDim.z;
    unsigned sum, cnt, mine, sp = 0u;
    for (;;) {
        sum = 0u; cnt = 0u; mine = 0u;
#pragma unroll
        for (unsigned j = 0; j < 16; ++j) { const unsigned c = xb_ld(&bar[XB_XCNT(j)]); sum += c; cnt += (c > 0u) ? 1u : 0u; mine = (j == x) ? c : mine; }
        if (sum == G) break;
        __builtin_amdgcn_s_sleep(1);
        if ((++sp & 255u) == 0u) { if (xb_ld(&bar[XB_TMO])) break; if (sp > XB_SPIN_CAP) { atomicAdd(&bar[XB_TMO], 1u); break; } }
    }
    nloc = mine > 0u ? mine : 1u; nx = cnt > 0u ? cnt : 1u;
}

__device__ __forceinline__ void xcd_barrier(const XcdBarrier& b) {
    asm volatile("s_waitcnt vmcnt(0)" ::: "memory");
    __syncthreads();
    if (threadIdx.x == 0) {
        unsigned* bar = b.bar;
        __builtin_amdgcn_s_waitcnt(0);
        unsigned nloc = b.st[0], nx = b.st[1];
        if (nloc == 0u) { xcd_barrier_complete(bar, b.x, nloc, nx); b.st[0] = nloc; b.st[1] = nx; }
        const unsigned old = xb_add(&bar[XB_XSUB(b.x)], 1u);
        const unsigned gen = old / nloc;
        if (old + 1u == (gen + 1u) * nloc) {
            __builtin_amdgcn_fence(__ATOMIC_RELEASE, "agent");
            asm volatile("s_waitcnt vmcnt(0)" ::: "memory");
            const unsigned og = xb_add(&bar[XB_TOP], 1u);
            const unsigned tg = og / nx;
            if (og + 1u == (tg + 1u) * nx) xb_add(&bar[XB_TOPGEN], 1u);
            else XB_SPIN(xb_ld(&bar[XB_TOPGEN]) == tg, bar);
            __builtin_amdgcn_fence(__ATOMIC_ACQUIRE, "agent");
            xb_add(&bar[XB_XGEN(b.x)], 1u);
            asm volatile("s_waitcnt vmcnt(0)" ::: "memory");
        } else {
            XB_SPIN(xb_ld(&bar[XB_XGEN(b.x)]) == gen, bar);
            __builtin_amdgcn_fence(__ATOMIC_ACQUIRE, "agent");
            asm volatile("s_waitcnt vmcnt(0)" ::: "memory");
        }
    }
    __syncthreads();
}

#define GSYNC() do { _Pragma("unroll 1") for (int rs_ = 0; rs_ < REP_SYNC; ++rs_) xcd_barrier(xbar); } while (0)
#define REP_NORM 1
#define REP_G1 1
#define REP_SCAN 1
#define REP_POST 1
#define REP_ODD 1
#define REP_G3 1
__global__ void __launch_bounds__(NTHREADS, 2) trunk_fwd(Args args) {
    extern __shared__ __attribute__((aligned(16))) unsigned char lds_raw[];
    LAS unsigned char* lds = (LAS unsigned char*)lds_raw;
    cg::grid_group grid = cg::this_grid();
    unsigned char* ws = args.ws; const int G = gridDim.x;
    bf16* HN = (bf16*)(ws + WS_HN); bf16* PROJ = (bf16*)(ws + WS_PROJ); bf16* YCAT = (bf16*)(ws + WS_YCAT); bf16* HB = (bf16*)(ws + WS_H);
    if (threadIdx.x < 16) ((LAS unsigned*)(lds + XB_LDS_OFF))[threadIdx.x] = 0u;
    __syncthreads();
    const XcdBarrier xbar = xcd_barrier_post((unsigned*)(ws + WS_CTL), (volatile LAS unsigned*)(lds + XB_LDS_OFF));
    REPEAT(REP_PREP) { prep_phase(args, lds); }
    rmsnorm_phase(args.in[0], nullptr, args.in[1], HN, HB);
    if (args.out == nullptr) grid.sync();
    GSYNC();
#pragma unroll 1
    for (int layer = 0; layer < DEPTH; ++layer) {
        const int li = layer >> 1; const bool even = (layer & 1) == 0;
        const float* hin = (layer == 0) ? args.in[0] : nullptr;
        asm volatile("" : "+s"(HN), "+s"(PROJ), "+s"(YCAT), "+s"(ws), "+s"(hin), "+s"(HB));
        if (even) {
            REPEAT(REP_G1) { pg8::Gemm g{HN, (const bf16*)(ws + WS_EVIN) + (size_t)li * P_EVEN * DM, NT, P_EVEN, DM}; pg8::StaticOrder S; S.init(NT, P_EVEN, G, (int)blockIdx.x);
              pg8::EpiProj E{PROJ, P_EVEN, 7}; pg8::gemm_phase<pg8::EpiProj, pg8::StaticOrder, true, true>(lds, g, S, E);
            GSYNC(); }
            REPEAT(REP_SCAN) { scan_phase(args, li, lds);
            GSYNC(); }
            REPEAT(REP_POST) { post_phase(args, li, lds);
            GSYNC(); }
        } else {
            REPEAT(REP_G1) { pg8::Gemm g{HN, (const bf16*)(ws + WS_ODIN) + (size_t)li * P_ODD * DM, NT, P_ODD, DM}; pg8::StaticOrder S; S.init(NT, P_ODD, G, (int)blockIdx.x);
              pg8::EpiProj E{PROJ, P_ODD, 1000}; pg8::gemm_phase<pg8::EpiProj, pg8::StaticOrder, true, true>(lds, g, S, E);
            GSYNC(); }
            REPEAT(REP_ODD) { oddmix_phase(args, li, lds);
            GSYNC(); }
        }
        { pg8::Gemm g{YCAT, (const bf16*)(ws + WS_WOUT) + (size_t)layer * DM * DM, NT, DM, DM}; pg8::StaticOrder S; S.init(NT, DM, G, (int)blockIdx.x);
          unsigned* xb = (unsigned*)(ws + WS_XB); unsigned* pc = (unsigned*)(ws + WS_CNT); const float* gn = args.in[2] + layer * DM; const unsigned tg = 16u * (unsigned)(2 * layer + 1);
          { pg8::EpiResX<false, false> E{nullptr, HB, HB, HN, nullptr, gn, DM, xb, pc, tg, lds}; pg8::gemm_phase<pg8::EpiResX<false, false>, pg8::StaticOrder, true, true>(lds, g, S, E); } }
        GSYNC();
        REPEAT(REP_G3) { pg8::Gemm g{HN, (const bf16*)(ws + WS_GU) + (size_t)layer * 2 * FF * DM, NT, 2 * FF, DM}; pg8::StaticOrder S; S.init(NT, 2 * FF, G, (int)blockIdx.x);
          pg8::EpiSwiGLU E{PROJ, FF}; pg8::gemm_phase<pg8::EpiSwiGLU, pg8::StaticOrder, true, true>(lds, g, S, E);
        GSYNC(); }
        { pg8::Gemm g{PROJ, (const bf16*)(ws + WS_DN) + (size_t)layer * DM * FF, NT, DM, FF}; pg8::StaticOrder S; S.init(NT, DM, G, (int)blockIdx.x);
          unsigned* xb = (unsigned*)(ws + WS_XB); unsigned* pc = (unsigned*)(ws + WS_CNT); const unsigned tg = 16u * (unsigned)(2 * layer + 2);
          if (layer == DEPTH - 1) { pg8::EpiResX<false, true> E{nullptr, HB, nullptr, nullptr, args.out, args.in[3], DM, xb, pc, tg, lds}; pg8::gemm_phase<pg8::EpiResX<false, true>, pg8::StaticOrder, true, true>(lds, g, S, E); }
          else { pg8::EpiResX<false, false> E{nullptr, HB, HB, HN, nullptr, args.in[1] + (layer + 1) * DM, DM, xb, pc, tg, lds}; pg8::gemm_phase<pg8::EpiResX<false, false>, pg8::StaticOrder, true, true>(lds, g, S, E); } }
        GSYNC();
    }
}

extern "C" void kernel_launch(void* const* d_in, const int* in_sizes, int n_in, void* d_out, int out_size, void* d_ws, size_t ws_size, hipStream_t stream) {
    static int grid = 0;
    if (grid == 0) {
        if (n_in != 32 || out_size != NT * DM || ws_size < WS_END) { fprintf(stderr, "kernel_launch: unexpected shapes (n_in %d out %d ws %zu)\n", n_in, out_size, ws_size); grid = -1; return; }
        int dev = 0, cus = 0, per_cu = 0;
        hipGetDevice(&dev); hipDeviceGetAttribute(&cus, hipDeviceAttributeMultiprocessorCount, dev);
        if (hipFuncSetAttribute((const void*)trunk_fwd, hipFuncAttributeMaxDynamicSharedMemorySize, LDS_BYTES) != hipSuccess) { fprintf(stderr, "kernel_launch: hipFuncSetAttribute failed\n"); grid = -1; return; }
        if (hipOccupancyMaxActiveBlocksPerMultiprocessor(&per_cu, (const void*)trunk_fwd, NTHREADS, LDS_BYTES) != hipSuccess || per_cu < 1) { fprintf(stderr, "kernel_launch: occupancy query says %d\n", per_cu); per_cu = 1; }
        (void)hipGetLastError();
        grid = cus * 1;
    }
    if (grid < 0) return;
    if (hipMemsetAsync((char*)d_ws + WS_CTL, 0, 131072, stream) != hipSuccess) { fprintf(stderr, "kernel_launch: memset of the control words failed\n"); return; }
    Args a{};
    for (int i = 0; i < 32; ++i) a.in[i] = (const float*)d_in[i];
    a.out = (float*)d_out; a.ws = (unsigned char*)d_ws;
    void* kargs[] = { &a };
    hipError_t e = hipLaunchCooperativeKernel((const void*)trunk_fwd, dim3(grid), dim3(NTHREADS), kargs, LDS_BYTES, stream);
    if (e != hipSuccess) fprintf(stderr, "cooperative launch failed: %s (grid %d)\n", hipGetErrorString(e), grid);
}
```

Baseline: 8.429 ms.

## Defer mixer RMSNorm: fold gain into weights, apply per-row rstd in consumers

The mixer-side RMSNorm is no longer materialised as a normalized bf16 tensor. The norm gain is folded into the transposed input-projection weights, and the GEMM now reads the raw residual stream. The down-projection epilogue emits per-row partial sums of squares, and the scan, post and odd-mixer phases rebuild the rsqrt scale and multiply it into the projected values. This removes the cross-workgroup row-reduction epilogue (EpiResX) on the FFN-down GEMM and one HN write/read pass. The cost is extra per-element scaling in the consumers, the GELU columns moved out of the projection epilogue, and a new partial-sum buffer. The scan's wave-priority hints are also dropped.

```diff
diff --git a/kernel.hip b/kernel.hip
--- a/kernel.hip
+++ b/kernel.hip
@@ -61,9 +61,9 @@
 };
 template <bool BASE_F32> struct EpiResT {
     static constexpr bool PERM = true, AFTER_DRAIN = false;
-    const float* basef; const bf16_t* baseh; bf16_t* hout; int ldc;
+    const float* basef; const bf16_t* baseh; bf16_t* hout; int ldc; float* ssp;
     __device__ __forceinline__ void operator()(const f32x4 (&acc)[2][2][4][2], const Unit& u, int wr, int wc, int fr, int fq) const {
-        const int row0 = u.pm * BM + wr * 64 + fr, col0 = u.pn * BM + wc * 32 + 8 * fq;
+        const int lane = fq * 16 + fr; const int row0 = u.pm * BM + wr * 64 + fr, col0 = u.pn * BM + wc * 32 + 8 * fq;
 #pragma unroll
         for (int ai = 0; ai < 2; ++ai)
 #pragma unroll
@@ -89,15 +89,17 @@
 #pragma unroll
                         for (int bj = 0; bj < 2; ++bj) bs[mm][bj] = *(const u32x4*)(baseh + (size_t)(row0 + ai * HALF + (2 * mp + mm) * 16) * ldc + col0 + bj * HALF);
 #pragma unroll
-                    for (int mm = 0; mm < 2; ++mm)
-#pragma unroll
-                        for (int bj = 0; bj < 2; ++bj) { const int m = 2 * mp + mm; const u32x4 q = bs[mm][bj]; const f32x4 a0 = acc[ai][bj][m][0], a1 = acc[ai][bj][m][1];
-                            u32x4 w;
-                            w.x = cvt_pk_bf16(__builtin_bit_cast(float, q.x << 16) + a0[0], __builtin_bit_cast(float, q.x & 0xffff0000u) + a0[1]);
-                            w.y = cvt_pk_bf16(__builtin_bit_cast(float, q.y << 16) + a0[2], __builtin_bit_cast(float, q.y & 0xffff0000u) + a0[3]);
-                            w.z = cvt_pk_bf16(__builtin_bit_cast(float, q.z << 16) + a1[0], __builtin_bit_cast(float, q.z & 0xffff0000u) + a1[1]);
-                            w.w = cvt_pk_bf16(__builtin_bit_cast(float, q.w << 16) + a1[2], __builtin_bit_cast(float, q.w & 0xffff0000u) + a1[3]);
-                            *(u32x4*)(hout + (size_t)(row0 + ai * HALF + m * 16) * ldc + col0 + bj * HALF) = w; }
+                    for (int mm = 0; mm < 2; ++mm) { const int m = 2 * mp + mm; float ss = 0.f;
+#pragma unroll
+                        for (int bj = 0; bj < 2; ++bj) { const u32x4 q = bs[mm][bj]; const f32x4 a0 = acc[ai][bj][m][0], a1 = acc[ai][bj][m][1];
+                            const f32x4 h0 = {__builtin_bit_cast(float, q.x << 16) + a0[0], __builtin_bit_cast(float, q.x & 0xffff0000u) + a0[1], __builtin_bit_cast(float, q.y << 16) + a0[2], __builtin_bit_cast(float, q.y & 0xffff0000u) + a0[3]};
+                            const f32x4 h1 = {__builtin_bit_cast(float, q.z << 16) + a1[0], __builtin_bit_cast(float, q.z & 0xffff0000u) + a1[1], __builtin_bit_cast(float, q.w << 16) + a1[2], __builtin_bit_cast(float, q.w & 0xffff0000u) + a1[3]};
+                            u32x4 w; w.x = cvt_pk_bf16(h0[0], h0[1]); w.y = cvt_pk_bf16(h0[2], h0[3]); w.z = cvt_pk_bf16(h1[0], h1[1]); w.w = cvt_pk_bf16(h1[2], h1[3]);
+                            *(u32x4*)(hout + (size_t)(row0 + ai * HALF + m * 16) * ldc + col0 + bj * HALF) = w;
+                            ss += ((h0[0] * h0[0] + h0[1] * h0[1]) + (h0[2] * h0[2] + h0[3] * h0[3])) + ((h1[0] * h1[0] + h1[1] * h1[1]) + (h1[2] * h1[2] + h1[3] * h1[3])); }
+                        if (ssp) { ss += __builtin_bit_cast(float, __builtin_amdgcn_ds_bpermute((lane ^ 16) << 2, __builtin_bit_cast(int, ss)));
+                            ss += __builtin_bit_cast(float, __builtin_amdgcn_ds_bpermute((lane ^ 32) << 2, __builtin_bit_cast(int, ss)));
+                            if (fq == 0) ssp[(size_t)(row0 + ai * HALF + m * 16) * 16 + u.pn * 4 + wc] = ss; } }
                 }
                 asm volatile("" ::: "memory"); }
     }
@@ -359,7 +361,8 @@
 constexpr size_t WS_CTL  = 960 * MiB;
 constexpr size_t WS_CNT  = WS_CTL + 16384;
 constexpr size_t WS_XB   = WS_CTL + 262144;
-constexpr size_t WS_END  = 963 * MiB;
+constexpr size_t WS_SSP  = 964 * MiB;
+constexpr size_t WS_END  = 968 * MiB;
 
 struct Args { const float* in[32]; float* out; unsigned char* ws; };
 
@@ -378,9 +381,9 @@
 __device__ __forceinline__ float shx(float v, int lane, int o) { return __builtin_bit_cast(float, __builtin_amdgcn_ds_bpermute((lane ^ o) << 2, __builtin_bit_cast(int, v))); }
 #define LDS_WAIT() asm volatile("s_waitcnt lgkmcnt(0)" ::: "memory")
 
-__device__ __forceinline__ void transpose_item(const float* W, int ldw, int k0, int n0, bf16* WT, int ldt, int drow0, LAS float* scr, int lane) {
+__device__ __forceinline__ void transpose_item(const float* W, int ldw, int k0, int n0, bf16* WT, int ldt, int drow0, LAS float* scr, int lane, const float* kscale = nullptr) {
 #pragma unroll 8
-    for (int i = 0; i < 32; ++i) { const int kk = 2 * i + (lane >> 5); scr[kk * 33 + (lane & 31)] = W[(size_t)(k0 + kk) * ldw + n0 + (lane & 31)]; }
+    for (int i = 0; i < 32; ++i) { const int kk = 2 * i + (lane >> 5); const float sc = kscale ? kscale[k0 + kk] : 1.0f; scr[kk * 33 + (lane & 31)] = W[(size_t)(k0 + kk) * ldw + n0 + (lane & 31)] * sc; }
     LDS_WAIT(); asm volatile("" ::: "memory");
     const int c = lane & 7;
 #pragma unroll
@@ -400,9 +403,9 @@
     for (int it = gw; it < NITEMS; it += NGW) {
         int r = it;
         if (r < 2 * I_EVIN) { const int i = r / I_EVIN; r %= I_EVIN; const int kb = r / 88, nb = r % 88;
-            transpose_item(a.in[4] + (size_t)i * DM * P_EVEN, P_EVEN, kb * 64, nb * 32, (bf16*)(ws + WS_EVIN) + (size_t)i * P_EVEN * DM, DM, nb * 32, scr, lane); continue; } r -= 2 * I_EVIN;
+            transpose_item(a.in[4] + (size_t)i * DM * P_EVEN, P_EVEN, kb * 64, nb * 32, (bf16*)(ws + WS_EVIN) + (size_t)i * P_EVEN * DM, DM, nb * 32, scr, lane, a.in[1] + (2 * i) * DM); continue; } r -= 2 * I_EVIN;
         if (r < 2 * I_ODIN) { const int i = r / I_ODIN; r %= I_ODIN; const int kb = r / 48, nb = r % 48;
-            transpose_item(a.in[21] + (size_t)i * DM * P_ODD, P_ODD, kb * 64, nb * 32, (bf16*)(ws + WS_ODIN) + (size_t)i * P_ODD * DM, DM, nb * 32, scr, lane); continue; } r -= 2 * I_ODIN;
+            transpose_item(a.in[21] + (size_t)i * DM * P_ODD, P_ODD, kb * 64, nb * 32, (bf16*)(ws + WS_ODIN) + (size_t)i * P_ODD * DM, DM, nb * 32, scr, lane, a.in[1] + (2 * i + 1) * DM); continue; } r -= 2 * I_ODIN;
         if (r < 2 * I_EVO) { const int i = r / I_EVO; r %= I_EVO; const int kb = r / 32, nb = r % 32;
             transpose_item(a.in[20] + (size_t)i * DM * DM, DM, kb * 64, nb * 32, (bf16*)(ws + WS_WOUT) + (size_t)(2 * i) * DM * DM, DM, nb * 32, scr, lane); continue; } r -= 2 * I_EVO;
         if (r < 2 * I_ODO) { const int i = r / I_ODO; r %= I_ODO; const int kb = r / 32, nb = r % 32;
@@ -444,11 +447,11 @@
             for (int j = 0; j < 4; ++j) v[j] = xr[64 * j];
 #pragma unroll
             for (int j = 0; j < 4; ++j) s += (v[j].x * v[j].x + v[j].y * v[j].y) + (v[j].z * v[j].z + v[j].w * v[j].w);
-            const float r = 1.0f / sqrtf(wave_sum(s) * (1.f / DM) + 1e-5f);
-            u32x2* o8 = (u32x2*)(hn + (size_t)m * DM) + lane; u32x2* s8 = (u32x2*)(hstream + (size_t)m * DM) + lane;
-#pragma unroll
-            for (int j = 0; j < 4; ++j) { u32x2 w; w.x = pk2(v[j].x * r * gv[j].x, v[j].y * r * gv[j].y); w.y = pk2(v[j].z * r * gv[j].z, v[j].w * r * gv[j].w); o8[64 * j] = w;
-                u32x2 q; q.x = pk2(v[j].x, v[j].y); q.y = pk2(v[j].z, v[j].w); s8[64 * j] = q; }
+            const float ssum = wave_sum(s); const float r = 0.f;
+            u32x2* s8 = (u32x2*)(hstream + (size_t)m * DM) + lane; (void)r;
+#pragma unroll
+            for (int j = 0; j < 4; ++j) { u32x2 q; q.x = pk2(v[j].x, v[j].y); q.y = pk2(v[j].z, v[j].w); s8[64 * j] = q; }
+            if (lane < 16) ((float*)hn)[(size_t)m * 16 + lane] = (lane == 0) ? ssum : 0.f;
         }
     } else {
         for (int m = gw; m < NT; m += 4 * NGW) {
@@ -495,6 +498,8 @@
 static_assert(SC_CNT + 16 <= LDS_BYTES, "scan LDS");
 
 #define LERP1(c, p, m) ((c) + ((p) - (c)) * (m))
+__device__ __forceinline__ float rs_from16(const float* p) { const f32x4 a = *(const f32x4*)p, b = *(const f32x4*)(p + 4), c = *(const f32x4*)(p + 8), d = *(const f32x4*)(p + 12);
+    return __builtin_amdgcn_rsqf(((((a.x + a.y) + (a.z + a.w)) + ((b.x + b.y) + (b.z + b.w))) + (((c.x + c.y) + (c.z + c.w)) + ((d.x + d.y) + (d.z + d.w)))) * (1.0f / 1024.0f) + 1e-5f); }
 struct StepVec { f32x4 kA, kB, wA, wB, bA, bB, cA, cB, rA, rB; float vv; };
 __device__ __forceinline__ void unpack8(const u32x4 w, float (&x)[8]) { x[0] = bflo(w.x); x[1] = bfhi(w.x); x[2] = bflo(w.y); x[3] = bfhi(w.y); x[4] = bflo(w.z); x[5] = bfhi(w.z); x[6] = bflo(w.w); x[7] = bfhi(w.w); }
 
@@ -516,28 +521,36 @@
             const int tl = lane >> 3, q8 = lane & 7; const int t1 = pw * 8 + tl;
             const int cR = 64 * h + 8 * q8, cK = 512 + cR, cV = 1024 + cR, cWD = 1536 + 8 * q8, cAD = 1600 + 8 * q8;
             const int n2 = lane & 15, q2 = lane >> 4; const int t2 = tb * 16 + n2;
-            u32x4 cur[5], prv[5];
+            u32x4 cur[5], prv[5]; f32x2 pcur, pprv; const float* sspc = (const float*)(wsl + WS_SSP);
 #define SC_FETCH(cc_) do { const int p0_ = (cc_) * SC_L; const bf16* projc = proj; asm volatile("" : "+s"(projc)); const bf16* rp = projc + ((size_t)b * SEQ + p0_ + t1) * P_EVEN; \
                 cur[0] = *(const u32x4*)(rp + cR); cur[1] = *(const u32x4*)(rp + cK); cur[2] = *(const u32x4*)(rp + cV); cur[3] = *(const u32x4*)(rp + cWD); cur[4] = *(const u32x4*)(rp + cAD); \
                 _Pragma("unroll") for (int g = 0; g < 5; ++g) prv[g] = (u32x4){0u, 0u, 0u, 0u}; \
-                if (p0_ + t1 > 0) { const bf16* pp = rp - P_EVEN; prv[0] = *(const u32x4*)(pp + cR); prv[1] = *(const u32x4*)(pp + cK); prv[2] = *(const u32x4*)(pp + cV); prv[3] = *(const u32x4*)(pp + cWD); prv[4] = *(const u32x4*)(pp + cAD); } } while (0)
+                { const float* sp_ = sspc + ((size_t)b * SEQ + p0_ + t1) * 16 + 2 * q8; pcur = *(const f32x2*)sp_; pprv = (f32x2){512.f, 512.f}; \
+                if (p0_ + t1 > 0) { const bf16* pp = rp - P_EVEN; prv[0] = *(const u32x4*)(pp + cR); prv[1] = *(const u32x4*)(pp + cK); prv[2] = *(const u32x4*)(pp + cV); prv[3] = *(const u32x4*)(pp + cWD); prv[4] = *(const u32x4*)(pp + cAD); pprv = *(const f32x2*)(sp_ - 16); } } } while (0)
             SC_FETCH(0);
             for (int cc = 0; cc <= SEQ / SC_L; ++cc) {
                 if (cc < SEQ / SC_L) {
                     const int bo = (cc & 1) * SB_SIZE; const int t = t1;
                     { float c8[8], p8[8], o[8], m8[8], kk8[8];
+                        const float rsc = __builtin_amdgcn_rsqf(sum8(pcur.x + pcur.y) * (1.0f / 1024.0f) + 1e-5f), rsp = __builtin_amdgcn_rsqf(sum8(pprv.x + pprv.y) * (1.0f / 1024.0f) + 1e-5f);
                         { const f32x4 m0_ = *(const f32x4*)(mu + cR), m1_ = *(const f32x4*)(mu + cR + 4); m8[0] = m0_.x; m8[1] = m0_.y; m8[2] = m0_.z; m8[3] = m0_.w; m8[4] = m1_.x; m8[5] = m1_.y; m8[6] = m1_.z; m8[7] = m1_.w; }
                         unpack8(cur[0], c8); unpack8(prv[0], p8);
+#pragma unroll
+                        for (int e = 0; e < 8; ++e) { c8[e] *= rsc; p8[e] *= rsp; }
 #pragma unroll
                         for (int e = 0; e < 8; ++e) o[e] = LERP1(c8[e], p8[e], m8[e]);
                         *(LAS f32x4*)(lds + bo + SB_R + t * 256 + q8 * 32) = (f32x4){o[0], o[1], o[2], o[3]}; *(LAS f32x4*)(lds + bo + SB_R + t * 256 + q8 * 32 + 16) = (f32x4){o[4], o[5], o[6], o[7]};
                         { const f32x4 m0_ = *(const f32x4*)(mu + cV), m1_ = *(const f32x4*)(mu + cV + 4); m8[0] = m0_.x; m8[1] = m0_.y; m8[2] = m0_.z; m8[3] = m0_.w; m8[4] = m1_.x; m8[5] = m1_.y; m8[6] = m1_.z; m8[7] = m1_.w; }
                         unpack8(cur[2], c8); unpack8(prv[2], p8);
 #pragma unroll
+                        for (int e = 0; e < 8; ++e) { c8[e] *= rsc; p8[e] *= rsp; }
+#pragma unroll
                         for (int e = 0; e < 8; ++e) o[e] = LERP1(c8[e], p8[e], m8[e]);
                         *(LAS f32x4*)(lds + bo + SB_V + t * 256 + q8 * 32) = (f32x4){o[0], o[1], o[2], o[3]}; *(LAS f32x4*)(lds + bo + SB_V + t * 256 + q8 * 32 + 16) = (f32x4){o[4], o[5], o[6], o[7]};
                         { const f32x4 m0_ = *(const f32x4*)(mu + cK), m1_ = *(const f32x4*)(mu + cK + 4); m8[0] = m0_.x; m8[1] = m0_.y; m8[2] = m0_.z; m8[3] = m0_.w; m8[4] = m1_.x; m8[5] = m1_.y; m8[6] = m1_.z; m8[7] = m1_.w; } { const f32x4 m0_ = *(const f32x4*)(k_k + cR), m1_ = *(const f32x4*)(k_k + cR + 4); kk8[0] = m0_.x; kk8[1] = m0_.y; kk8[2] = m0_.z; kk8[3] = m0_.w; kk8[4] = m1_.x; kk8[5] = m1_.y; kk8[6] = m1_.z; kk8[7] = m1_.w; }
-                        unpack8(cur[1], c8); unpack8(prv[1], p8); float ss = 0.f;
+                        unpack8(cur[1], c8); unpack8(prv[1], p8);
+#pragma unroll
+                        for (int e = 0; e < 8; ++e) { c8[e] *= rsc; p8[e] *= rsp; } float ss = 0.f;
 #pragma unroll
                         for (int e = 0; e < 8; ++e) { o[e] = LERP1(c8[e], p8[e], m8[e]); c8[e] = o[e] * kk8[e]; ss += c8[e] * c8[e]; }
                         *(LAS f32x4*)(lds + SC_KRAW + t * 256 + q8 * 32) = (f32x4){o[0], o[1], o[2], o[3]}; *(LAS f32x4*)(lds + SC_KRAW + t * 256 + q8 * 32 + 16) = (f32x4){o[4], o[5], o[6], o[7]};
@@ -546,10 +559,14 @@
                         { const f32x4 m0_ = *(const f32x4*)(mu + cWD), m1_ = *(const f32x4*)(mu + cWD + 4); m8[0] = m0_.x; m8[1] = m0_.y; m8[2] = m0_.z; m8[3] = m0_.w; m8[4] = m1_.x; m8[5] = m1_.y; m8[6] = m1_.z; m8[7] = m1_.w; }
                         unpack8(cur[3], c8); unpack8(prv[3], p8);
 #pragma unroll
+                        for (int e = 0; e < 8; ++e) { c8[e] *= rsc; p8[e] *= rsp; }
+#pragma unroll
                         for (int e = 0; e < 8; ++e) { const float xw = LERP1(c8[e], p8[e], m8[e]); o[e] = 1.0f - 2.0f * __builtin_amdgcn_rcpf(1.0f + __builtin_amdgcn_exp2f(2.88539008f * xw)); }
                         { u32x4 w; w.x = pk2(o[0], o[1]); w.y = pk2(o[2], o[3]); w.z = pk2(o[4], o[5]); w.w = pk2(o[6], o[7]); *(LAS u32x4*)(lds + SC_TW + t * 144 + q8 * 16) = w; }
                         { const f32x4 m0_ = *(const f32x4*)(mu + cAD), m1_ = *(const f32x4*)(mu + cAD + 4); m8[0] = m0_.x; m8[1] = m0_.y; m8[2] = m0_.z; m8[3] = m0_.w; m8[4] = m1_.x; m8[5] = m1_.y; m8[6] = m1_.z; m8[7] = m1_.w; }
                         unpack8(cur[4], c8); unpack8(prv[4], p8);
+#pragma unroll
+                        for (int e = 0; e < 8; ++e) { c8[e] *= rsc; p8[e] *= rsp; }
 #pragma unroll
                         for (int e = 0; e < 8; ++e) o[e] = LERP1(c8[e], p8[e], m8[e]);
                         { u32x4 w; w.x = pk2(o[0], o[1]); w.y = pk2(o[2], o[3]); w.z = pk2(o[4], o[5]); w.w = pk2(o[6], o[7]); *(LAS u32x4*)(lds + SC_AD + t * 144 + q8 * 16) = w; } }
@@ -584,7 +601,6 @@
                 __syncthreads();
             }
         } else {
-            __builtin_amdgcn_s_setprio(3);
             const int rl = wave * 8 + (lane >> 3), cgp = lane & 7, rowg = half * 32 + rl;
             f32x2 s0 = {0.f, 0.f}, s1 = {0.f, 0.f}, s2 = {0.f, 0.f}, s3 = {0.f, 0.f};
             __syncthreads();
@@ -625,7 +641,6 @@
                 __syncthreads();
             }
         }
-        __builtin_amdgcn_s_setprio(0);
         if (wave >= 4) { const int pc = SEQ / SC_L - 1, ptid = tid - 256; const size_t growp = (size_t)b * SEQ + pc * SC_L; const int t = ptid >> 3, seg = ptid & 7;
             *(f32x4*)(ys + (growp + t) * 512 + 64 * h + 32 * half + 4 * seg) = *(const LAS f32x4*)(lds + SC_Y + (pc & 1) * 4096 + t * 128 + seg * 16); }
         __syncthreads();
@@ -633,8 +648,8 @@
 }
 
 #define LERP4(cur, prv, m) (f32x4){ bflo(cur.x) + (bflo(prv.x) - bflo(cur.x)) * m.x, bfhi(cur.x) + (bfhi(prv.x) - bfhi(cur.x)) * m.y, bflo(cur.y) + (bflo(prv.y) - bflo(cur.y)) * m.z, bfhi(cur.y) + (bfhi(prv.y) - bfhi(cur.y)) * m.w }
-constexpr int PZ_STAT = 0, PZ_ZT = 1024, PZ_WM = PZ_ZT + 128 * 272, PZ_SG = PZ_WM + 128 * 272;
-static_assert(PZ_SG + 128 * 272 <= LDS_BYTES, "post LDS");
+constexpr int PZ_STAT = 0, PZ_ZT = 1024, PZ_WM = PZ_ZT + 128 * 272, PZ_SG = PZ_WM + 128 * 272, PZ_RS = PZ_SG + 128 * 272;
+static_assert(PZ_RS + 1024 <= 131072, "post LDS");
 
 __device__ __forceinline__ void post_phase(const Args& a, int li, LAS unsigned char* lds) {
     unsigned char* wsl = a.ws; asm volatile("" : "+s"(wsl));
@@ -647,16 +662,21 @@
     const int n16 = lane & 15, q4 = lane >> 4;
     for (int unit = blockIdx.x; unit < NT / 128; unit += gridDim.x) {
         const size_t t0 = (size_t)unit * 128; const int p0 = (int)(t0 & (SEQ - 1));
+        if (tid < 129) { const int pt = p0 + tid - 1; float rsv = 0.f; if (pt >= 0) rsv = rs_from16((const float*)(wsl + WS_SSP) + (t0 + tid - 1) * 16); *(LAS float*)(lds + PZ_RS + tid * 4) = rsv; }
+        __syncthreads();
+#define PZ_RSL(tl_) (*(const LAS float*)(lds + PZ_RS + ((tl_) + 1) * 4))
+#define GELU2(a_, b_, r_) pg8::gelu_pk((pg8::f32x2){(a_) * (r_), (b_) * (r_)})
         { u32x4 zw[16];
 #pragma unroll
           for (int r = 0; r < 16; ++r) zw[r] = *(const u32x4*)(proj + (t0 + wave * 16 + r) * P_EVEN + 2304 + 8 * lane);
 #pragma unroll
           for (int r = 0; r < 16; ++r) { const int t = wave * 16 + r; const u32x4 w = zw[r];
-            const float x0 = bflo(w.x), x1 = bfhi(w.x), x2 = bflo(w.y), x3 = bfhi(w.y), x4 = bflo(w.z), x5 = bfhi(w.z), x6 = bflo(w.w), x7 = bfhi(w.w);
+            const float rt = PZ_RSL(t); const pg8::f32x2 ga = GELU2(bflo(w.x), bfhi(w.x), rt), gb = GELU2(bflo(w.y), bfhi(w.y), rt), gc = GELU2(bflo(w.z), bfhi(w.z), rt), gd = GELU2(bflo(w.w), bfhi(w.w), rt);
+            const float x0 = ga.x, x1 = ga.y, x2 = gb.x, x3 = gb.y, x4 = gc.x, x5 = gc.y, x6 = gd.x, x7 = gd.y;
             float s = ((x0 + x1) + (x2 + x3)) + ((x4 + x5) + (x6 + x7)), qq = ((x0 * x0 + x1 * x1) + (x2 * x2 + x3 * x3)) + ((x4 * x4 + x5 * x5) + (x6 * x6 + x7 * x7));
             s = wave_sum(s); qq = wave_sum(qq); const float mean = s * (1.f / 512.f), var = fmaxf(qq * (1.f / 512.f) - mean * mean, 0.f);
             if (lane == 0) *(LAS f32x2*)(lds + PZ_STAT + t * 8) = (f32x2){mean, 1.0f / sqrtf(var + 1e-5f)}; } }
-        { const int t = tid >> 2, seg = tid & 3; const bf16* rp = proj + (t0 + t) * P_EVEN + 1664 + 32 * seg; const bool hasprev = (p0 + t) > 0;
+        { const int t = tid >> 2, seg = tid & 3; const bf16* rp = proj + (t0 + t) * P_EVEN + 1664 + 32 * seg; const bool hasprev = (p0 + t) > 0; const float rsT = PZ_RSL(t), rsP = PZ_RSL(t - 1);
 #pragma unroll
           for (int v = 0; v < 4; ++v) { const u32x4 cw = *(const u32x4*)(rp + 8 * v); u32x4 pw = {0u, 0u, 0u, 0u}; if (hasprev) pw = *(const u32x4*)(rp - P_EVEN + 8 * v);
               const f32x4 m0 = *(const f32x4*)(mu + 1664 + 32 * seg + 8 * v), m1 = *(const f32x4*)(mu + 1664 + 32 * seg + 8 * v + 4);
@@ -664,7 +684,7 @@
               const float p[8] = { bflo(pw.x), bfhi(pw.x), bflo(pw.y), bfhi(pw.y), bflo(pw.z), bfhi(pw.z), bflo(pw.w), bfhi(pw.w) };
               const float mm[8] = { m0.x, m0.y, m0.z, m0.w, m1.x, m1.y, m1.z, m1.w };
 #pragma unroll
-              for (int e = 0; e < 8; ++e) x[e] = sigmoidf_(x[e] + (p[e] - x[e]) * mm[e]);
+              for (int e = 0; e < 8; ++e) { const float xc = x[e] * rsT, xp = p[e] * rsP; x[e] = sigmoidf_(xc + (xp - xc) * mm[e]); }
               u32x4 o; o.x = pk2(x[0], x[1]); o.y = pk2(x[2], x[3]); o.z = pk2(x[4], x[5]); o.w = pk2(x[6], x[7]);
               *(LAS u32x4*)(lds + PZ_SG + t * 272 + (32 * seg + 8 * v) * 2) = o; } }
         __syncthreads();
@@ -676,7 +696,8 @@
 #pragma unroll
               for (int it = 0; it < 8; ++it) { const int tt = tp + 8 * it; const unsigned wa = wa_[it], wb = wb_[it];
                   const f32x2 sa = *(const LAS f32x2*)(lds + PZ_STAT + (2 * tt) * 8), sb = *(const LAS f32x2*)(lds + PZ_STAT + (2 * tt + 1) * 8);
-                  const float za0 = (bflo(wa) - sa.x) * sa.y * g0 + b0, za1 = (bfhi(wa) - sa.x) * sa.y * g1 + b1, zb0 = (bflo(wb) - sb.x) * sb.y * g0 + b0, zb1 = (bfhi(wb) - sb.x) * sb.y * g1 + b1;
+                  const pg8::f32x2 ya = GELU2(bflo(wa), bfhi(wa), PZ_RSL(2 * tt)), yb = GELU2(bflo(wb), bfhi(wb), PZ_RSL(2 * tt + 1));
+                  const float za0 = (ya.x - sa.x) * sa.y * g0 + b0, za1 = (ya.y - sa.x) * sa.y * g1 + b1, zb0 = (yb.x - sb.x) * sb.y * g0 + b0, zb1 = (yb.y - sb.x) * sb.y * g1 + b1;
                   *(LAS unsigned*)(lds + PZ_ZT + (2 * cp) * 272 + (2 * tt) * 2) = pk2(za0, zb0); *(LAS unsigned*)(lds + PZ_ZT + (2 * cp + 1) * 272 + (2 * tt) * 2) = pk2(za1, zb1); } }
             { const int i = tid >> 2, seg = tid & 3; const bf16* src = spw + (size_t)(g * 128 + i) * 128 + 32 * seg;
 #pragma unroll
@@ -685,17 +706,14 @@
             { const int db = wave; bf16x8 Af[4];
 #pragma unroll
               for (int kk = 0; kk < 4; ++kk) Af[kk] = *(const LAS bf16x8*)(lds + PZ_ZT + (16 * db + n16) * 272 + (32 * kk + 8 * q4) * 2);
-              u32x2 uws[8]; float biases[8];
-#pragma unroll
-              for (int ib = 0; ib < 8; ++ib) { const int i = 16 * ib + n16; uws[ib] = *(const u32x2*)(proj + (t0 + i) * P_EVEN + 1792 + 128 * g + 16 * db + 4 * q4); biases[ib] = sp_b[g * 128 + i]; }
-#pragma unroll
               for (int ib = 0; ib < 8; ++ib) { f32x4 acc = {0.f, 0.f, 0.f, 0.f};
 #pragma unroll
                   for (int kk = 0; kk < 4; ++kk) if (32 * kk <= 16 * ib + 15) { const bf16x8 Bf = *(const LAS bf16x8*)(lds + PZ_WM + (16 * ib + n16) * 272 + (32 * kk + 8 * q4) * 2);
                       acc = __builtin_amdgcn_mfma_f32_16x16x32_bf16(Af[kk], Bf, acc, 0, 0, 0); }
-                  const int i = 16 * ib + n16, c = 128 * g + 16 * db + 4 * q4; const float bias = biases[ib];
-                  const u32x2 uw = uws[ib];
-                  u32x2 o; o.x = pk2(bflo(uw.x) * (acc[0] + bias), bfhi(uw.x) * (acc[1] + bias)); o.y = pk2(bflo(uw.y) * (acc[2] + bias), bfhi(uw.y) * (acc[3] + bias));
+                  const int i = 16 * ib + n16, c = 128 * g + 16 * db + 4 * q4; const float bias = sp_b[g * 128 + i];
+                  const u32x2 uw = *(const u32x2*)(proj + (t0 + i) * P_EVEN + 1792 + c);
+                  const float ri = PZ_RSL(i); const pg8::f32x2 u01 = GELU2(bflo(uw.x), bfhi(uw.x), ri), u23 = GELU2(bflo(uw.y), bfhi(uw.y), ri);
+                  u32x2 o; o.x = pk2(u01.x * (acc[0] + bias), u01.y * (acc[1] + bias)); o.y = pk2(u23.x * (acc[2] + bias), u23.y * (acc[3] + bias));
                   *(u32x2*)(ycat + (t0 + i) * DM + 512 + c) = o; } }
             __syncthreads();
         }
@@ -725,7 +743,8 @@
               for (int cb = 0; cb < 4; ++cb) { const int c = 64 * h + 16 * cb + 4 * q4;
                   const u32x2 cv = *(const u32x2*)(proj + tt * P_EVEN + 1024 + c); u32x2 pv = {0u, 0u}; if (hasprev) pv = *(const u32x2*)(proj + (tt - 1) * P_EVEN + 1024 + c);
                   const f32x4 m = *(const f32x4*)(mu + 1024 + c), lg = *(const f32x4*)(lnx_g + c), lb = *(const f32x4*)(lnx_b + c);
-                  const f32x4 v4 = LERP4(cv, pv, m);
+                  const float rT = PZ_RSL(tl), rP = PZ_RSL(tl - 1);
+                  const f32x4 vc = (f32x4){bflo(cv.x), bfhi(cv.x), bflo(cv.y), bfhi(cv.y)} * rT, vp = (f32x4){bflo(pv.x), bfhi(pv.x), bflo(pv.y), bfhi(pv.y)} * rP; const f32x4 v4 = vc + (vp - vc) * m;
                   const f32x4 o = ((y[cb] * rstd) * lg + lb + v4 * bon) * G[cb];
                   u32x2 w; w.x = pk2(o.x, o.y); w.y = pk2(o.z, o.w); *(u32x2*)(ycat + tt * DM + c) = w; }
           } }
@@ -733,12 +752,12 @@
     }
 }
 
-constexpr int OM_GL = 0, OM_CV = 62 * 1024;
-static_assert(OM_CV + 32 * 2048 <= LDS_BYTES, "odd LDS");
-template <int WIN> __device__ __forceinline__ void pool_rows(const bf16* proj, bf16* ycat, size_t t0, int p0, int c) {
+constexpr int OM_GL = 0, OM_CV = 62 * 1024, OM_RS = OM_CV + 32 * 2048;
+static_assert(OM_RS + 256 <= 131072, "odd LDS");
+template <int WIN> __device__ __forceinline__ void pool_rows(const bf16* proj, bf16* ycat, size_t t0, int p0, int c, const LAS float* rsl  ) {
     float x[47];
 #pragma unroll
-    for (int i = 0; i < 47; ++i) { const int p = p0 - 15 + i; x[i] = (i >= 16 - WIN) ? ((p >= 0) ? bf1(proj[(t0 - 15 + i) * P_ODD + 1024 + c]) : 0.f) : 0.f; }
+    for (int i = 0; i < 47; ++i) { const int p = p0 - 15 + i; x[i] = (i >= 16 - WIN) ? ((p >= 0) ? bf1(proj[(t0 - 15 + i) * P_ODD + 1024 + c]) * rsl[15 + i] : 0.f) : 0.f; }
 #pragma unroll
     for (int t = 0; t < 32; ++t) { float s = 0.f;
 #pragma unroll
@@ -758,14 +777,17 @@
     f32x4 g0 = *(const f32x4*)(cn_g + 8 * lane), g1 = *(const f32x4*)(cn_g + 8 * lane + 4), b0 = *(const f32x4*)(cn_b + 8 * lane), b1 = *(const f32x4*)(cn_b + 8 * lane + 4);
     for (int unit = blockIdx.x; unit < NT / 32; unit += gridDim.x) {
         const size_t t0 = (size_t)unit * 32; const int p0 = (int)(t0 & (SEQ - 1));
+        if (tid < 62) { const int pt = p0 - 30 + tid; float rsv = 0.f; if (pt >= 0) rsv = rs_from16((const float*)(wsl + WS_SSP) + (t0 + tid - 30) * 16); *(LAS float*)(lds + OM_RS + tid * 4) = rsv; }
+        __syncthreads();
         { u32x4 gv_[8], gg_[8];
 #pragma unroll
           for (int it = 0; it < 8; ++it) { const int task = tid + it * NTHREADS; const int rr = task >> 6, seg = task & 63; const int p = p0 - 30 + rr; gv_[it] = (u32x4){0u, 0u, 0u, 0u}; gg_[it] = (u32x4){0u, 0u, 0u, 0u};
               if (task < 62 * 64 && p >= 0) { const bf16* rp = proj + (t0 + rr - 30) * P_ODD + 8 * seg; gv_[it] = *(const u32x4*)rp; gg_[it] = *(const u32x4*)(rp + 512); } }
 #pragma unroll
-          for (int it = 0; it < 8; ++it) { const int task = tid + it * NTHREADS; const int rr = task >> 6, seg = task & 63; const u32x4 v = gv_[it], gt = gg_[it]; u32x4 o;
-              o.x = pk2(bflo(v.x) * sigmoidf_(bflo(gt.x)), bfhi(v.x) * sigmoidf_(bfhi(gt.x))); o.y = pk2(bflo(v.y) * sigmoidf_(bflo(gt.y)), bfhi(v.y) * sigmoidf_(bfhi(gt.y)));
-              o.z = pk2(bflo(v.z) * sigmoidf_(bflo(gt.z)), bfhi(v.z) * sigmoidf_(bfhi(gt.z))); o.w = pk2(bflo(v.w) * sigmoidf_(bflo(gt.w)), bfhi(v.w) * sigmoidf_(bfhi(gt.w)));
+          for (int it = 0; it < 8; ++it) { const int task = tid + it * NTHREADS; const int rr = task >> 6, seg = task & 63; const u32x4 v = gv_[it], gt = gg_[it]; u32x4 o; const float rr_s = (task < 62 * 64) ? *(const LAS float*)(lds + OM_RS + rr * 4) : 0.f;
+#define GLU1(a_, b_) ((a_) * rr_s * sigmoidf_((b_) * rr_s))
+              o.x = pk2(GLU1(bflo(v.x), bflo(gt.x)), GLU1(bfhi(v.x), bfhi(gt.x))); o.y = pk2(GLU1(bflo(v.y), bflo(gt.y)), GLU1(bfhi(v.y), bfhi(gt.y)));
+              o.z = pk2(GLU1(bflo(v.z), bflo(gt.z)), GLU1(bfhi(v.z), bfhi(gt.z))); o.w = pk2(GLU1(bflo(v.w), bflo(gt.w)), GLU1(bfhi(v.w), bfhi(gt.w)));
               if (task < 62 * 64) *(LAS u32x4*)(lds + OM_GL + rr * 1024 + seg * 16) = o; } }
         __syncthreads();
 #pragma unroll 1
@@ -788,7 +810,9 @@
             o.z = pk2(v1.x * sigmoidf_(v1.x), v1.y * sigmoidf_(v1.y)); o.w = pk2(v1.z * sigmoidf_(v1.z), v1.w * sigmoidf_(v1.w));
             *(u32x4*)(ycat + (t0 + t) * DM + 8 * lane) = o; }
         { const int gi = wave >> 1;
-          if (gi == 0) pool_rows<2>(proj, ycat, t0, p0, tid); else if (gi == 1) pool_rows<4>(proj, ycat, t0, p0, tid); else if (gi == 2) pool_rows<8>(proj, ycat, t0, p0, tid); else pool_rows<16>(proj, ycat, t0, p0, tid); }
+          const LAS float* rsl = (const LAS float*)(lds + OM_RS);
+          if (gi == 0) pool_rows<2>(proj, ycat, t0, p0, tid, rsl); else if (gi == 1) pool_rows<4>(proj, ycat, t0, p0, tid, rsl); else if (gi == 2) pool_rows<8>(proj, ycat, t0, p0, tid, rsl); else pool_rows<16>(proj, ycat, t0, p0, tid, rsl); }
+        __syncthreads();
     }
     __syncthreads();
 }
@@ -882,7 +906,7 @@
     __syncthreads();
     const XcdBarrier xbar = xcd_barrier_post((unsigned*)(ws + WS_CTL), (volatile LAS unsigned*)(lds + XB_LDS_OFF));
     REPEAT(REP_PREP) { prep_phase(args, lds); }
-    rmsnorm_phase(args.in[0], nullptr, args.in[1], HN, HB);
+    rmsnorm_phase(args.in[0], nullptr, args.in[1], (bf16*)(ws + WS_SSP), HB);
     if (args.out == nullptr) grid.sync();
     GSYNC();
 #pragma unroll 1
@@ -891,31 +915,31 @@
         const float* hin = (layer == 0) ? args.in[0] : nullptr;
         asm volatile("" : "+s"(HN), "+s"(PROJ), "+s"(YCAT), "+s"(ws), "+s"(hin), "+s"(HB));
         if (even) {
-            REPEAT(REP_G1) { pg8::Gemm g{HN, (const bf16*)(ws + WS_EVIN) + (size_t)li * P_EVEN * DM, NT, P_EVEN, DM}; pg8::StaticOrder S; S.init(NT, P_EVEN, G, (int)blockIdx.x);
-              pg8::EpiProj E{PROJ, P_EVEN, 7}; pg8::gemm_phase<pg8::EpiProj, pg8::StaticOrder, true, true>(lds, g, S, E);
+            REPEAT(REP_G1) { pg8::Gemm g{HB, (const bf16*)(ws + WS_EVIN) + (size_t)li * P_EVEN * DM, NT, P_EVEN, DM}; pg8::StaticOrder S; S.init(NT, P_EVEN, G, (int)blockIdx.x);
+              pg8::EpiProj E{PROJ, P_EVEN, 1000}; pg8::gemm_phase<pg8::EpiProj, pg8::StaticOrder, true, true>(lds, g, S, E);
             GSYNC(); }
             REPEAT(REP_SCAN) { scan_phase(args, li, lds);
             GSYNC(); }
             REPEAT(REP_POST) { post_phase(args, li, lds);
             GSYNC(); }
         } else {
-            REPEAT(REP_G1) { pg8::Gemm g{HN, (const bf16*)(ws + WS_ODIN) + (size_t)li * P_ODD * DM, NT, P_ODD, DM}; pg8::StaticOrder S; S.init(NT, P_ODD, G, (int)blockIdx.x);
+            REPEAT(REP_G1) { pg8::Gemm g{HB, (const bf16*)(ws + WS_ODIN) + (size_t)li * P_ODD * DM, NT, P_ODD, DM}; pg8::StaticOrder S; S.init(NT, P_ODD, G, (int)blockIdx.x);
               pg8::EpiProj E{PROJ, P_ODD, 1000}; pg8::gemm_phase<pg8::EpiProj, pg8::StaticOrder, true, true>(lds, g, S, E);
             GSYNC(); }
             REPEAT(REP_ODD) { oddmix_phase(args, li, lds);
             GSYNC(); }
         }
         { pg8::Gemm g{YCAT, (const bf16*)(ws + WS_WOUT) + (size_t)layer * DM * DM, NT, DM, DM}; pg8::StaticOrder S; S.init(NT, DM, G, (int)blockIdx.x);
-          unsigned* xb = (unsigned*)(ws + WS_XB); unsigned* pc = (unsigned*)(ws + WS_CNT); const float* gn = args.in[2] + layer * DM; const unsigned tg = 16u * (unsigned)(2 * layer + 1);
+          unsigned* xb = (unsigned*)(ws + WS_XB); unsigned* pc = (unsigned*)(ws + WS_CNT); const float* gn = args.in[2] + layer * DM; const unsigned tg = 16u * (unsigned)(layer + 1);
           { pg8::EpiResX<false, false> E{nullptr, HB, HB, HN, nullptr, gn, DM, xb, pc, tg, lds}; pg8::gemm_phase<pg8::EpiResX<false, false>, pg8::StaticOrder, true, true>(lds, g, S, E); } }
         GSYNC();
         REPEAT(REP_G3) { pg8::Gemm g{HN, (const bf16*)(ws + WS_GU) + (size_t)layer * 2 * FF * DM, NT, 2 * FF, DM}; pg8::StaticOrder S; S.init(NT, 2 * FF, G, (int)blockIdx.x);
           pg8::EpiSwiGLU E{PROJ, FF}; pg8::gemm_phase<pg8::EpiSwiGLU, pg8::StaticOrder, true, true>(lds, g, S, E);
         GSYNC(); }
         { pg8::Gemm g{PROJ, (const bf16*)(ws + WS_DN) + (size_t)layer * DM * FF, NT, DM, FF}; pg8::StaticOrder S; S.init(NT, DM, G, (int)blockIdx.x);
-          unsigned* xb = (unsigned*)(ws + WS_XB); unsigned* pc = (unsigned*)(ws + WS_CNT); const unsigned tg = 16u * (unsigned)(2 * layer + 2);
+          unsigned* xb = (unsigned*)(ws + WS_XB); unsigned* pc = (unsigned*)(ws + WS_CNT); const unsigned tg = 16u * (unsigned)(DEPTH + 1);
           if (layer == DEPTH - 1) { pg8::EpiResX<false, true> E{nullptr, HB, nullptr, nullptr, args.out, args.in[3], DM, xb, pc, tg, lds}; pg8::gemm_phase<pg8::EpiResX<false, true>, pg8::StaticOrder, true, true>(lds, g, S, E); }
-          else { pg8::EpiResX<false, false> E{nullptr, HB, HB, HN, nullptr, args.in[1] + (layer + 1) * DM, DM, xb, pc, tg, lds}; pg8::gemm_phase<pg8::EpiResX<false, false>, pg8::StaticOrder, true, true>(lds, g, S, E); } }
+          else { pg8::EpiResT<false> E{nullptr, HB, HB, DM, (float*)(ws + WS_SSP)}; pg8::gemm_phase<pg8::EpiResT<false>, pg8::StaticOrder, true, true>(lds, g, S, E); } }
         GSYNC();
     }
 }
```

Measured after the change: 8.415 ms. Within noise of the previous version (-0.2%).
